# Performance work log

Hardware: AMD Instinct MI355X
Metric: run time of the kernel (lower is better)

## Reference

```python
"""One inference step of a hybrid diffusion / flow-matching backbone (DEPTH trunk layers).

Every layer (same weights for context and latent tokens):
  macaron half-step SwiGLU FFN (residual weight 1/2)
  -> parallel head-group token mixing: ONE combined input projection whose columns are split into
     [S5 diagonal SSM (256 ch) | 2-D neighbourhood attention q,k,v (8 heads x 64) | spatial-gating MLP u,v (256 ch)],
     outputs concatenated into ONE output projection
  -> macaron half-step SwiGLU FFN.
Each sub-layer: pre-RMSNorm, adaLN shift/scale/gate from SiLU(cond) through a per-layer linear map
(cond = c for latent tokens, the learned constant c_ctx for context tokens).

Group (i) context pass: x_prompt (BATCH, SEQ, D_MODEL); context tokens read only context tokens.
Group (ii) denoising step: x_sample (DEC_BATCH, DEC_SEQ, D_MODEL), latent grid row = t // GRID_W,
col = t % GRID_W, conditioning c (DEC_BATCH, D_MODEL), cached context tensors of PAST_LEN tokens.

Cache / state inputs:
  cache_k, cache_v : (DEC_BATCH, DEPTH, PAST_LEN, NA_HEADS, NA_HEAD_DIM)  QK-normed context keys / values
  state_ssm        : (DEC_BATCH, DEPTH, 2, SSM_GROUPS, SSM_STATE, 2)  final context scan state
                     [direction (fwd, bwd), group, state index, (real, imag)]
Returns (y_prompt, y_sample, new_cache_k, new_cache_v, new_state_ssm):
  y_prompt      (BATCH, SEQ, D_MODEL)
  y_sample      (DEC_BATCH, DEC_SEQ, D_MODEL)
  new_cache_k   (BATCH, DEPTH, SEQ, NA_HEADS, NA_HEAD_DIM)
  new_cache_v   (BATCH, DEPTH, SEQ, NA_HEADS, NA_HEAD_DIM)
  new_state_ssm (BATCH, DEPTH, 2, SSM_GROUPS, SSM_STATE, 2)
"""
import math
import jax
import jax.numpy as jnp
from jax import lax
import numpy as np

D_MODEL = 1024
BATCH = 32
SEQ = 256
DEPTH = 2
DEC_BATCH = 4
DEC_SEQ = 4096
PAST_LEN = 256

GRID_W = 64
D_MIX = D_MODEL
SSM_WIDTH = D_MIX // 4
SSM_CH_PER_GROUP = 16
SSM_GROUPS = SSM_WIDTH // SSM_CH_PER_GROUP
SSM_STATE = 64
NA_WIDTH = D_MIX // 2
NA_HEAD_DIM = 64
NA_HEADS = NA_WIDTH // NA_HEAD_DIM
NA_MAX_ROWS = 8
NA_COLS = 16
GM_WIDTH = D_MIX - SSM_WIDTH - NA_WIDTH
GM_GROUPS = 4
GM_CHUNK = 128
D_FF = 2816
N_MOD = 9
IN_COLS = SSM_WIDTH + 3 * NA_WIDTH + 2 * GM_WIDTH
IN_SPLITS = (SSM_WIDTH, SSM_WIDTH + NA_WIDTH, SSM_WIDTH + 2 * NA_WIDTH, SSM_WIDTH + 3 * NA_WIDTH)
ATTN_Q_BLOCK = 128
RMS_EPS = 1e-6
LN_EPS = 1e-5
NEG_INF = -1e30


def rmsnorm(x, g):
    x32 = x.astype(jnp.float32)
    y = x32 * lax.rsqrt(jnp.mean(x32 * x32, axis=-1, keepdims=True) + RMS_EPS)
    return (y * g.astype(jnp.float32)).astype(x.dtype)


def layernorm(x):
    x32 = x.astype(jnp.float32)
    xc = x32 - jnp.mean(x32, axis=-1, keepdims=True)
    var = jnp.mean(xc * xc, axis=-1, keepdims=True)
    return (xc * lax.rsqrt(var + LN_EPS)).astype(x.dtype)


def modulate(h, shift, scale):
    return h * (1.0 + scale) + shift


def swiglu_ffn(h, w_in, w_out):
    gate, up = jnp.split(h @ w_in, 2, axis=-1)
    return (jax.nn.silu(gate) * up) @ w_out


def adaln(cond, w_ada, b_ada):
    mod = jax.nn.silu(cond) @ w_ada + b_ada
    return mod.reshape(cond.shape[0], N_MOD, D_MODEL)


def _linear_recurrence(e1, e2):
    a1, b1 = e1
    a2, b2 = e2
    return a1 * a2, a2 * b1 + b2


def ssm_mixer(x_ssm, lp, init_state):
    '''S5-style bidirectional diagonal SSM. x_ssm (B, L, SSM_WIDTH).
    init_state None (context: zero start, returns final states) or (B, 2, G, P, 2).'''
    f32 = jnp.float32
    b_, seq_len, _ = x_ssm.shape
    u = x_ssm.astype(f32).reshape(b_, seq_len, SSM_GROUPS, SSM_CH_PER_GROUP)
    uc = u.astype(jnp.complex64)
    y = lp['ssm_d'].astype(f32).reshape(SSM_GROUPS, SSM_CH_PER_GROUP) * u
    finals = []
    for d in range(2):
        reverse = d == 1
        lam = lax.complex(lp['ssm_lambda_re'][d].astype(f32), lp['ssm_lambda_im'][d].astype(f32))
        dt = jnp.exp(lp['ssm_log_dt'][d].astype(f32))[:, None]
        lbar = jnp.exp(lam * dt)
        b_mat = lax.complex(lp['ssm_b_re'][d].astype(f32), lp['ssm_b_im'][d].astype(f32))
        bbar = ((lbar - 1.0) / lam)[..., None] * b_mat
        c_mat = lax.complex(lp['ssm_c_re'][d].astype(f32), lp['ssm_c_im'][d].astype(f32))
        bu = jnp.einsum('gpc,blgc->blgp', bbar, uc)
        if init_state is not None:
            s0 = lax.complex(init_state[:, d, ..., 0].astype(f32), init_state[:, d, ..., 1].astype(f32))
            edge = seq_len - 1 if reverse else 0
            bu = bu.at[:, edge].add(lbar * s0)
        a = jnp.broadcast_to(lbar, bu.shape)
        _, s = lax.associative_scan(_linear_recurrence, (a, bu), axis=1, reverse=reverse)
        y = y + jnp.real(jnp.einsum('gcp,blgp->blgc', c_mat, s))
        if init_state is None:
            fin = s[:, 0] if reverse else s[:, seq_len - 1]
            finals.append(jnp.stack([jnp.real(fin), jnp.imag(fin)], axis=-1))
    y = jax.nn.gelu(y.reshape(b_, seq_len, SSM_WIDTH))
    y = y * jax.nn.sigmoid(y @ lp['ssm_glu_w'].astype(f32) + lp['ssm_glu_b'].astype(f32))
    final_state = jnp.stack(finals, axis=1) if init_state is None else None
    return y.astype(x_ssm.dtype), final_state


def dense_attention(q, k, v):
    '''Context-only softmax attention, 128-query blocks. q, k, v (B, S, H, Dh) -> (B, S, H*Dh).'''
    b_, s_len, h_, dh = q.shape
    nb = s_len // ATTN_Q_BLOCK
    qb = jnp.moveaxis(q.reshape(b_, nb, ATTN_Q_BLOCK, h_, dh), 1, 0)
    scale = dh ** -0.5

    def block(qi):
        s = jnp.einsum('bqhd,bkhd->bhqk', qi, k).astype(jnp.float32) * scale
        p = jax.nn.softmax(s, axis=-1).astype(v.dtype)
        return jnp.einsum('bhqk,bkhd->bqhd', p, v)

    out = lax.map(block, qb)
    return jnp.moveaxis(out, 0, 1).reshape(b_, s_len, h_ * dh)


def neighbourhood_attention(q, k, v, k_ctx, v_ctx, rpb):
    '''2-D neighbourhood attention over the latent grid plus all context keys in one softmax.
    q, k, v (B, L, H, Dh); k_ctx, v_ctx (B, P, H, Dh); rpb (H, 2*NA_MAX_ROWS-1, 2*NA_COLS-1).'''
    b_, seq_len, h_, dh = q.shape
    rows = seq_len // GRID_W
    kh = min(NA_MAX_ROWS, rows)
    kw = NA_COLS
    kb = 2 * kw
    nb = GRID_W // kw
    qcol = np.arange(GRID_W).reshape(nb, kw)
    kc0 = np.clip(np.arange(nb) * kw - kw // 2, 0, GRID_W - kb)
    kcol = kc0[:, None] + np.arange(kb)[None, :]
    cs = np.clip(qcol - kw // 2, 0, GRID_W - kw)
    win = (kcol[:, None, :] >= cs[:, :, None]) & (kcol[:, None, :] < cs[:, :, None] + kw)
    dc = np.clip(kcol[:, None, :] - qcol[:, :, None], -(kw - 1), kw - 1) + (kw - 1)
    bias_c = rpb[:, :, dc]
    q_g = q.reshape(b_, rows, GRID_W, h_, dh)
    k_g = k.reshape(b_, rows, GRID_W, h_, dh)
    v_g = v.reshape(b_, rows, GRID_W, h_, dh)
    scale = dh ** -0.5

    def row_block(r):
        rs = jnp.clip(r - kh // 2, 0, rows - kh)
        k_blk = lax.dynamic_slice_in_dim(k_g, rs, kh, axis=1)[:, :, kcol]
        v_blk = lax.dynamic_slice_in_dim(v_g, rs, kh, axis=1)[:, :, kcol]
        q_r = lax.dynamic_index_in_dim(q_g, r, axis=1, keepdims=False).reshape(b_, nb, kw, h_, dh)
        s_win = jnp.einsum('bnqhd,bknchd->bhnqkc', q_r, k_blk).astype(jnp.float32) * scale
        dr = rs + jnp.arange(kh) - r + (NA_MAX_ROWS - 1)
        bias = jnp.transpose(jnp.take(bias_c, dr, axis=1), (0, 2, 3, 1, 4))
        s_win = jnp.where(win[None, None, :, :, None, :], s_win + bias[None].astype(jnp.float32), NEG_INF)
        s_ctx = jnp.einsum('bnqhd,bkhd->bhnqk', q_r, k_ctx).astype(jnp.float32) * scale
        logits = jnp.concatenate([s_win.reshape(b_, h_, nb, kw, kh * kb), s_ctx], axis=-1)
        p = jax.nn.softmax(logits, axis=-1).astype(v.dtype)
        p_win = p[..., :kh * kb].reshape(b_, h_, nb, kw, kh, kb)
        p_ctx = p[..., kh * kb:]
        o = jnp.einsum('bhnqkc,bknchd->bnqhd', p_win, v_blk) + jnp.einsum('bhnqk,bkhd->bnqhd', p_ctx, v_ctx)
        return o.reshape(b_, GRID_W, h_, dh)

    out = lax.map(row_block, jnp.arange(rows))
    return jnp.moveaxis(out, 0, 1).reshape(b_, seq_len, h_ * dh)


def spatial_gating(uv, ws, bs):
    '''gMLP spatial gating on chunks of 128 positions. uv (B, L, 2*GM_WIDTH); ws (G, 128, 128); bs (G, 128).'''
    b_, seq_len, _ = uv.shape
    u, v = jnp.split(jax.nn.gelu(uv), 2, axis=-1)
    v = layernorm(v)
    vc = v.reshape(b_, seq_len // GM_CHUNK, GM_CHUNK, GM_GROUPS, GM_WIDTH // GM_GROUPS)
    sp = jnp.einsum('gij,bnjgc->bnigc', ws, vc) + jnp.transpose(bs)[:, :, None]
    return u * sp.reshape(b_, seq_len, GM_WIDTH)


def token_mixing(h, lp, ctx_kv, ssm_init):
    b_, seq_len, _ = h.shape
    x_ssm, q, k, v, uv = jnp.split(h @ lp['w_in'], IN_SPLITS, axis=-1)
    y_ssm, ssm_final = ssm_mixer(x_ssm, lp, ssm_init)
    q = rmsnorm(q.reshape(b_, seq_len, NA_HEADS, NA_HEAD_DIM), lp['na_q_norm'])
    k = rmsnorm(k.reshape(b_, seq_len, NA_HEADS, NA_HEAD_DIM), lp['na_k_norm'])
    v = v.reshape(b_, seq_len, NA_HEADS, NA_HEAD_DIM)
    if ctx_kv is None:
        y_na = dense_attention(q, k, v)
    else:
        y_na = neighbourhood_attention(q, k, v, ctx_kv[0], ctx_kv[1], lp['na_rpb'])
    y_gm = spatial_gating(uv, lp['gm_ws'], lp['gm_bs'])
    out = jnp.concatenate([y_ssm, y_na, y_gm], axis=-1) @ lp['w_out']
    ctx_state = (k, v, ssm_final) if ctx_kv is None else None
    return out, ctx_state


def trunk_layer(x, mod, lp, ctx_kv, ssm_init):
    mod = mod.astype(x.dtype)
    sh1, sc1, g1, sh2, sc2, g2, sh3, sc3, g3 = [mod[:, i][:, None, :] for i in range(N_MOD)]
    h = modulate(rmsnorm(x, lp['norm_ffn1']), sh1, sc1)
    x = x + 0.5 * g1 * swiglu_ffn(h, lp['ffn1_w_in'], lp['ffn1_w_out'])
    h = modulate(rmsnorm(x, lp['norm_mix']), sh2, sc2)
    mix, ctx_state = token_mixing(h, lp, ctx_kv, ssm_init)
    x = x + g2 * mix
    h = modulate(rmsnorm(x, lp['norm_ffn2']), sh3, sc3)
    x = x + 0.5 * g3 * swiglu_ffn(h, lp['ffn2_w_in'], lp['ffn2_w_out'])
    return x, ctx_state


def setup_inputs(seed: int = 0) -> dict:
    key = jax.random.key(seed)
    ks = jax.random.split(key, 40)
    f32 = jnp.float32

    def nrm(k, shape, scale):
        return jax.random.normal(k, shape, f32) * scale

    def gain(k, shape):
        return 1.0 + 0.01 * jax.random.normal(k, shape, f32)

    ssm_shape = (DEPTH, 2, SSM_GROUPS, SSM_STATE)
    n_idx = jnp.arange(SSM_STATE, dtype=f32)
    return {
        'x_prompt': nrm(ks[0], (BATCH, SEQ, D_MODEL), 1.0),
        'x_sample': nrm(ks[1], (DEC_BATCH, DEC_SEQ, D_MODEL), 1.0),
        'c': nrm(ks[2], (DEC_BATCH, D_MODEL), 1.0),
        'cache_k': nrm(ks[3], (DEC_BATCH, DEPTH, PAST_LEN, NA_HEADS, NA_HEAD_DIM), 1.0),
        'cache_v': nrm(ks[4], (DEC_BATCH, DEPTH, PAST_LEN, NA_HEADS, NA_HEAD_DIM), 1.0),
        'state_ssm': nrm(ks[5], (DEC_BATCH, DEPTH, 2, SSM_GROUPS, SSM_STATE, 2), 0.1),
        'c_ctx': nrm(ks[6], (D_MODEL,), 1.0),
        'w_ada': nrm(ks[7], (DEPTH, D_MODEL, N_MOD * D_MODEL), 0.02),
        'b_ada': nrm(ks[8], (DEPTH, N_MOD * D_MODEL), 0.02),
        'norm_ffn1': gain(ks[9], (DEPTH, D_MODEL)),
        'ffn1_w_in': nrm(ks[10], (DEPTH, D_MODEL, 2 * D_FF), D_MODEL ** -0.5),
        'ffn1_w_out': nrm(ks[11], (DEPTH, D_FF, D_MODEL), D_FF ** -0.5),
        'norm_mix': gain(ks[12], (DEPTH, D_MODEL)),
        'w_in': nrm(ks[13], (DEPTH, D_MODEL, IN_COLS), D_MODEL ** -0.5),
        'w_out': nrm(ks[14], (DEPTH, D_MIX, D_MODEL), D_MIX ** -0.5),
        'ssm_lambda_re': -0.5 + nrm(ks[15], ssm_shape, 0.01),
        'ssm_lambda_im': math.pi * n_idx + nrm(ks[16], ssm_shape, 0.01),
        'ssm_log_dt': jax.random.uniform(ks[17], (DEPTH, 2, SSM_GROUPS), f32, math.log(1e-3), math.log(1e-1)),
        'ssm_b_re': nrm(ks[18], (DEPTH, 2, SSM_GROUPS, SSM_STATE, SSM_CH_PER_GROUP), (2 * SSM_CH_PER_GROUP) ** -0.5),
        'ssm_b_im': nrm(ks[19], (DEPTH, 2, SSM_GROUPS, SSM_STATE, SSM_CH_PER_GROUP), (2 * SSM_CH_PER_GROUP) ** -0.5),
        'ssm_c_re': nrm(ks[20], (DEPTH, 2, SSM_GROUPS, SSM_CH_PER_GROUP, SSM_STATE), (2 * SSM_STATE) ** -0.5),
        'ssm_c_im': nrm(ks[21], (DEPTH, 2, SSM_GROUPS, SSM_CH_PER_GROUP, SSM_STATE), (2 * SSM_STATE) ** -0.5),
        'ssm_d': nrm(ks[22], (DEPTH, SSM_WIDTH), 1.0),
        'ssm_glu_w': nrm(ks[23], (DEPTH, SSM_WIDTH, SSM_WIDTH), SSM_WIDTH ** -0.5),
        'ssm_glu_b': nrm(ks[24], (DEPTH, SSM_WIDTH), 0.02),
        'na_q_norm': gain(ks[25], (DEPTH, NA_HEAD_DIM)),
        'na_k_norm': gain(ks[26], (DEPTH, NA_HEAD_DIM)),
        'na_rpb': nrm(ks[27], (DEPTH, NA_HEADS, 2 * NA_MAX_ROWS - 1, 2 * NA_COLS - 1), 0.1),
        'gm_ws': nrm(ks[28], (DEPTH, GM_GROUPS, GM_CHUNK, GM_CHUNK), GM_CHUNK ** -0.5),
        'gm_bs': gain(ks[29], (DEPTH, GM_GROUPS, GM_CHUNK)),
        'norm_ffn2': gain(ks[30], (DEPTH, D_MODEL)),
        'ffn2_w_in': nrm(ks[31], (DEPTH, D_MODEL, 2 * D_FF), D_MODEL ** -0.5),
        'ffn2_w_out': nrm(ks[32], (DEPTH, D_FF, D_MODEL), D_FF ** -0.5),
    }


def reference(x_prompt, x_sample, c, cache_k, cache_v, state_ssm, c_ctx, w_ada, b_ada,
              norm_ffn1, ffn1_w_in, ffn1_w_out, norm_mix, w_in, w_out,
              ssm_lambda_re, ssm_lambda_im, ssm_log_dt, ssm_b_re, ssm_b_im, ssm_c_re, ssm_c_im,
              ssm_d, ssm_glu_w, ssm_glu_b, na_q_norm, na_k_norm, na_rpb, gm_ws, gm_bs,
              norm_ffn2, ffn2_w_in, ffn2_w_out):
    stacked = {
        'norm_ffn1': norm_ffn1, 'ffn1_w_in': ffn1_w_in, 'ffn1_w_out': ffn1_w_out,
        'norm_mix': norm_mix, 'w_in': w_in, 'w_out': w_out,
        'ssm_lambda_re': ssm_lambda_re, 'ssm_lambda_im': ssm_lambda_im, 'ssm_log_dt': ssm_log_dt,
        'ssm_b_re': ssm_b_re, 'ssm_b_im': ssm_b_im, 'ssm_c_re': ssm_c_re, 'ssm_c_im': ssm_c_im,
        'ssm_d': ssm_d, 'ssm_glu_w': ssm_glu_w, 'ssm_glu_b': ssm_glu_b,
        'na_q_norm': na_q_norm, 'na_k_norm': na_k_norm, 'na_rpb': na_rpb,
        'gm_ws': gm_ws, 'gm_bs': gm_bs,
        'norm_ffn2': norm_ffn2, 'ffn2_w_in': ffn2_w_in, 'ffn2_w_out': ffn2_w_out,
    }
    xp = x_prompt
    xs = x_sample
    new_k, new_v, new_s = [], [], []
    for l in range(DEPTH):
        lp = {name: arr[l] for name, arr in stacked.items()}
        mod_ctx = adaln(c_ctx[None, :], w_ada[l], b_ada[l])
        xp, (k_c, v_c, s_c) = trunk_layer(xp, mod_ctx, lp, None, None)
        new_k.append(k_c)
        new_v.append(v_c)
        new_s.append(s_c)
        mod_lat = adaln(c, w_ada[l], b_ada[l])
        xs, _ = trunk_layer(xs, mod_lat, lp, (cache_k[:, l], cache_v[:, l]), state_ssm[:, l])
    new_cache_k = jnp.stack(new_k, axis=1)
    new_cache_v = jnp.stack(new_v, axis=1)
    new_state_ssm = jnp.stack(new_s, axis=1)
    return (xp, xs, new_cache_k, new_cache_v, new_state_ssm)
```

## Files before the change

kernel.hip:

```cpp
#include <hip/hip_runtime.h>
#include <hip/hip_cooperative_groups.h>
#include <cstdio>
#include <cstdint>

typedef unsigned short bf16_t;
namespace {
constexpr int D = 1024, BATCH = 32, SEQ = 256, DEPTH = 2, DB = 4, DSEQ = 4096, PAST = 256;
constexpr int GW = 64, SSMW = 256, NAW = 512, NH = 8, HD = 64, GMW = 256, FF = 2816, NMOD = 9, INC = 2304;
constexpr int SG = 16, SC = 16, SP = 64;
constexpr int MC = BATCH * SEQ, ML = DB * DSEQ, MT = MC + ML;
constexpr size_t MiB = 1u << 20;
constexpr size_t WS_CTL = 0, WS_MOD = 1 * MiB, WS_SSMP = 2 * MiB, WS_CK = 3 * MiB, WS_CVT = 5 * MiB, WS_E = 7 * MiB;
constexpr size_t WS_WSB = 13 * MiB, WS_GLT = 13 * MiB + MiB / 2;
constexpr size_t WS_BMF = 14 * MiB, WS_CFF = 14 * MiB + MiB / 2;
constexpr size_t WS_SHW = MiB + 384 * 1024, WS_ROWSS = 15 * MiB, WS_WN = 15 * MiB + 768 * 1024;
constexpr int SHW_LAYER = 5 * (2 * 2 * FF + INC), SHW_J1 = 5 * 2 * FF, SHW_J2 = 5 * (2 * FF + INC);
constexpr size_t WS_W = 16 * MiB, WS_H = 96 * MiB, WS_ACT = 144 * MiB;
constexpr size_t WS_XSSM = 144 * MiB, WS_Q = 168 * MiB, WS_K = 192 * MiB, WS_VT = 216 * MiB, WS_U = 240 * MiB, WS_VG = 252 * MiB;
constexpr size_t WS_SIN = 264 * MiB, WS_MIX = 276 * MiB, WS_XH2B = 324 * MiB, WS_END = 332 * MiB;
constexpr size_t XH_OUT_OFF = 48 * MiB; constexpr int XH2_SPLIT_PM = 80;
constexpr size_t O_YP = 0, O_YS = (size_t)MC * D, O_CK = (size_t)MT * D, O_CV = O_CK + (size_t)BATCH * DEPTH * SEQ * NAW,
                 O_ST = O_CV + (size_t)BATCH * DEPTH * SEQ * NAW;

__device__ __forceinline__ float bf2f(bf16_t v) { return __uint_as_float(((unsigned)v) << 16); }
__device__ __forceinline__ bf16_t f2bf(float f) { unsigned u = __float_as_uint(f); return (bf16_t)((u + 0x7fffu + ((u >> 16) & 1u)) >> 16); }
__device__ __forceinline__ float silu_f(float x) { return x / (1.f + __expf(-x)); }
__device__ __forceinline__ float gelu_tanh(float x) { const float u = 0.7978845608028654f * (x + 0.044715f * x * x * x); return 0.5f * x * (1.f + tanhf(u)); }
__device__ __forceinline__ int modrow(int m) { return m < MC ? 0 : 1 + (m - MC) / DSEQ; }
__device__ __forceinline__ float wave_sum(float v) {
#pragma unroll
    for (int o = 1; o < 64; o <<= 1) v += __shfl_xor(v, o);
    return v;
}

struct Params {
    const float* in[33];
    float* out;
    unsigned char* ws;
    int ph_lo, ph_hi, rep_mask, pad;
};


template <int OFF> __device__ __forceinline__ unsigned long long karg64() {
    unsigned long long v;
    asm volatile("s_load_dwordx2 %0, %1, %2\n\ts_waitcnt lgkmcnt(0)" : "=s"(v) : "s"(__builtin_amdgcn_kernarg_segment_ptr()), "i"(OFF) : "memory");
    return v;
}
__device__ __forceinline__ int tid_opaque() { int t = threadIdx.x; asm volatile("" : "+v"(t)); return t; }
#define GASP __attribute__((address_space(1)))
#define PIN(i) ((const float*)(const GASP float*)karg64<8 * (i)>())
#define POUT ((float*)(GASP float*)karg64<8 * 33>())
#define PWS ((unsigned char*)(GASP unsigned char*)karg64<8 * 34>())
constexpr int NWAVES = 8, LDS_BYTES = 147456, LDS_CTL_OFF = LDS_BYTES - 64, CW_BAR = 4096, CW_PASSA = 1024, CW_PASSA_TOP = 3200;
constexpr size_t WL_STRIDE = 40 * MiB, WO_W1A = 0, WO_W2A = 11 * MiB, WO_WIN = 16 * MiB + MiB / 2, WO_WOUT = 21 * MiB, WO_W1B = 23 * MiB, WO_W2B = 34 * MiB;
enum { PH_PRO = 0, PH_X0 = 1, PH_F1IN = 2, PH_F1OUT, PH_WIN, PH_MIX1, PH_MIX2, PH_WOUT, PH_F2IN, PH_F2OUT, PH_PER_LAYER = 8 };
constexpr int NPHASES = 2 + DEPTH * PH_PER_LAYER;
constexpr int PROBE_REP_MASK = 0;


namespace pg8 {
#define PG8_LAS __attribute__((address_space(3)))
typedef unsigned short bf16_t;
typedef short bf16x8 __attribute__((ext_vector_type(8)));
typedef float f32x4 __attribute__((ext_vector_type(4)));
typedef unsigned u32x4 __attribute__((ext_vector_type(4)));
constexpr int BM = 256, BK = 64, HALF = 128, HTB = HALF * BK * 2  , STAGE_BYTES = 8 * HTB, NXCD = 8, WGM = 8;

__host__ __device__ __forceinline__ int lds_byte(int r, int c) { const int st = (r >> 4) * 2 + (c >> 5), rr = r & 15, cc = c & 31, ob = rr * 64 + cc * 2; return st * 1024 + (ob ^ (((ob >> 9) & 1) << 5)); }
__host__ __device__ __forceinline__ void stage_rc(int b, int& R, int& C) { const int st = b / 1024, sb = b % 1024, swz = sb ^ (((sb >> 9) & 1) << 5); R = (st >> 1) * 16 + swz / 64; C = (st & 1) * 32 + (swz % 64) / 2; }
__host__ __device__ __forceinline__ int perm32(int rho) { const int n = rho >> 4, i = rho & 15; return 8 * (i >> 2) + 4 * n + (i & 3); }

struct Unit { int pm, pn, mask; };
struct Gemm { const bf16_t* A; const bf16_t* Bt; int M, N, K; };

struct StaticOrder {
    int nM, nN, nwg, G, c;
    __host__ __device__ void init(int M, int N, int G_, int c_) { nM = M / BM; nN = N / BM; nwg = nM * nN; G = G_; c = c_; }
    __host__ __device__ bool next(int i, Unit& u) const {
        const int rfull = nwg / G, left = nwg - rfull * G;
        long L = (long)i * G + c; u.mask = 3;
        if (i == rfull && left > 0 && 2 * left <= G) { if (c >= 2 * left) return false; L = (long)i * G + (c >> 1); u.mask = 1 << (c & 1); }
        if (L >= nwg) return false;
        int wgid = (int)L; { const int q = nwg / NXCD, r = nwg % NXCD, xcd = wgid % NXCD, off = wgid / NXCD; wgid = (xcd < r ? xcd * (q + 1) : r * (q + 1) + (xcd - r) * q) + off; }
        const int nig = WGM * nN, gid = wgid / nig, fm = gid * WGM, gsz = (nM - fm) < WGM ? (nM - fm) : WGM;
        u.pm = fm + ((wgid % nig) % gsz); u.pn = (wgid % nig) / gsz; return true;
    }
    __device__ __forceinline__ void a_ready(const Unit&) const {}
    __device__ __forceinline__ void done(const Unit&) const {}
};
__device__ __forceinline__ unsigned cvt_pk_bf16(float lo, float hi) { unsigned r; asm volatile("v_cvt_pk_bf16_f32 %0, %1, %2" : "=v"(r) : "v"(lo), "v"(hi)); return r; }

__device__ __forceinline__ float silu_fast(float x) { return x * __builtin_amdgcn_rcpf(1.f + __builtin_amdgcn_exp2f(-1.4426950408889634f * x)); }
__device__ __forceinline__ float gelu_fast(float x) {
    const float u2 = 1.5957691216057308f * (x + 0.044715f * x * x * x);
    return x * __builtin_amdgcn_rcpf(1.f + __builtin_amdgcn_exp2f(-1.4426950408889634f * u2));
}
struct EpiFfnIn {
    static constexpr bool PERM = true, AFTER_DRAIN = false;
    int l, second;
    __device__ __forceinline__ void operator()(const f32x4 (&acc)[2][2][4][2], const Unit& u, int wr, int wc, int fr, int fq) const {
        asm volatile("" : "+v"(fr), "+v"(fq));
        unsigned char* ws = PWS; bf16_t* ACT = (bf16_t*)(ws + WS_ACT);
        const float* rowss = (const float*)(ws + WS_ROWSS) + (size_t)(l * 3 + (second ? 2 : 0)) * MT; const float* shw = (const float*)(ws + WS_SHW) + (size_t)l * SHW_LAYER + (second ? SHW_J2 : 0);
        const int row0 = u.pm * 256 + wr * 64 + fr, col0 = u.pn * 128 + wc * 32 + 8 * fq;
        const float* sp = shw + (size_t)modrow(u.pm * 256) * (2 * FF) + u.pn * 256 + wc * 32 + 8 * fq;
        const f32x4 sg0 = *(const f32x4*)sp, sg1 = *(const f32x4*)(sp + 4), su0 = *(const f32x4*)(sp + 128), su1 = *(const f32x4*)(sp + 132);
#pragma unroll
        for (int ai = 0; ai < 2; ++ai) if ((u.mask >> ai) & 1)
#pragma unroll
            for (int m = 0; m < 4; ++m) {
                const int row = row0 + ai * 128 + m * 16;
                const float ri = rsqrtf(rowss[row] * (1.f / D) + 1e-6f);
                const f32x4 g0 = acc[ai][0][m][0] * ri + sg0, g1 = acc[ai][0][m][1] * ri + sg1, u0 = acc[ai][1][m][0] * ri + su0, u1 = acc[ai][1][m][1] * ri + su1;
                u32x4 w;
                w.x = cvt_pk_bf16(silu_fast(g0[0]) * u0[0], silu_fast(g0[1]) * u0[1]); w.y = cvt_pk_bf16(silu_fast(g0[2]) * u0[2], silu_fast(g0[3]) * u0[3]);
                w.z = cvt_pk_bf16(silu_fast(g1[0]) * u1[0], silu_fast(g1[1]) * u1[1]); w.w = cvt_pk_bf16(silu_fast(g1[2]) * u1[2], silu_fast(g1[3]) * u1[3]);
                *(u32x4*)(ACT + (size_t)row * FF + col0) = w;
            }
    }
};
typedef _Float16 f16x8 __attribute__((ext_vector_type(8)));
typedef _Float16 f16x4 __attribute__((ext_vector_type(4)));
typedef float f32x8 __attribute__((ext_vector_type(8)));
struct EpiRes {
    static constexpr bool PERM = true, AFTER_DRAIN = false;
    int l, kind;
    __device__ __forceinline__ void operator()(const f32x4 (&acc)[2][2][4][2], const Unit& u, int wr, int wc, int fr, int fq) const {
        asm volatile("" : "+v"(fr), "+v"(fq));
        unsigned char* ws = PWS; float* X = POUT;
        const int step = l * 3 + kind;
        const bool out_f32 = step == DEPTH * 3 - 1;
        const GASP unsigned char* rp; GASP unsigned char* wp;
        if (out_f32) rp = (const GASP unsigned char*)(u.pm < XH2_SPLIT_PM ? ws + WS_W : ws + WS_XH2B - (size_t)XH2_SPLIT_PM * 256 * D * 2);
        else rp = (const GASP unsigned char*)X + XH_OUT_OFF;
        if (out_f32) wp = (GASP unsigned char*)X;
        else if (step == DEPTH * 3 - 2) wp = (GASP unsigned char*)(u.pm < XH2_SPLIT_PM ? ws + WS_W : ws + WS_XH2B - (size_t)XH2_SPLIT_PM * 256 * D * 2);
        else wp = (GASP unsigned char*)X + XH_OUT_OFF;
        const int row0 = u.pm * 256 + wr * 64 + fr, mr = modrow(u.pm * 256);
        const float fac = kind == 1 ? 1.f : 0.5f;
        const float* gate = (const float*)(ws + WS_MOD) + ((size_t)l * 5 + mr) * NMOD * D + (kind == 0 ? 2 : kind == 1 ? 5 : 8) * D;
        const int nl = kind == 2 ? l + 1 : l, nn = nl * 3 + (kind == 0 ? 1 : kind == 1 ? 2 : 0);
        const bool wn = nl < DEPTH;
        bf16_t* H = (bf16_t*)(ws + WS_H); const float* wnp = (const float*)(ws + WS_WN) + ((size_t)nn * 5 + mr) * D; float* rowss_next = (float*)(ws + WS_ROWSS) + (size_t)nn * MT;
        f32x4 ga[2], gb[2], wa[2], wb[2];
#pragma unroll
        for (int bj = 0; bj < 2; ++bj) {
            const int col = u.pn * 256 + bj * 128 + wc * 32 + 8 * fq;
            ga[bj] = *(const f32x4*)(gate + col) * fac; gb[bj] = *(const f32x4*)(gate + col + 4) * fac;
            wa[bj] = (f32x4){0.f, 0.f, 0.f, 0.f}; wb[bj] = wa[bj];
            if (wn) { wa[bj] = *(const f32x4*)(wnp + col); wb[bj] = *(const f32x4*)(wnp + col + 4); }
        }
#pragma unroll
        for (int ai = 0; ai < 2; ++ai) if ((u.mask >> ai) & 1)
#pragma unroll
            for (int m = 0; m < 4; ++m) {
                const int row = row0 + ai * 128 + m * 16;
                float ssq = 0.f;
#pragma unroll
                for (int bj = 0; bj < 2; ++bj) {
                    const size_t ro = (size_t)row * D + u.pn * 256 + bj * 128 + wc * 32 + 8 * fq;
                    f32x4 x0, x1;
                    { const f32x8 fv = __builtin_convertvector(*(const GASP f16x8*)((const GASP _Float16*)rp + ro), f32x8); x0 = fv.lo; x1 = fv.hi; }
                    x0 += ga[bj] * acc[ai][bj][m][0]; x1 += gb[bj] * acc[ai][bj][m][1];
                    if (out_f32) { GASP float* x = (GASP float*)wp + ro; *(GASP f32x4*)x = x0; *(GASP f32x4*)(x + 4) = x1; }
                    else { f32x8 fv; fv.lo = x0; fv.hi = x1; *(GASP f16x8*)((GASP _Float16*)wp + ro) = __builtin_convertvector(fv, f16x8); }
                    if (wn) {
                        ssq += ((x0[0] * x0[0] + x0[1] * x0[1]) + (x0[2] * x0[2] + x0[3] * x0[3])) + ((x1[0] * x1[0] + x1[1] * x1[1]) + (x1[2] * x1[2] + x1[3] * x1[3]));
                        const f32x4 h0 = x0 * wa[bj], h1 = x1 * wb[bj];
                        u32x4 w; w.x = cvt_pk_bf16(h0[0], h0[1]); w.y = cvt_pk_bf16(h0[2], h0[3]); w.z = cvt_pk_bf16(h1[0], h1[1]); w.w = cvt_pk_bf16(h1[2], h1[3]);
                        *(u32x4*)(H + ro) = w;
                    }
                }
                if (wn) { ssq += __shfl_xor(ssq, 16); ssq += __shfl_xor(ssq, 32); if (fq == 0) (void)__hip_atomic_fetch_add(rowss_next + row, ssq, __ATOMIC_RELAXED, __HIP_MEMORY_SCOPE_AGENT); }
            }
    }
};
struct EpiWin {
    static constexpr bool PERM = true, AFTER_DRAIN = false;
    int l;
    __device__ __forceinline__ void operator()(f32x4 (&acc)[2][2][4][2], const Unit& u, int wr, int wc, int fr, int fq) const {
        asm volatile("" : "+v"(fr), "+v"(fq));
        unsigned char* ws = PWS; float* out = POUT; const float* qn = PIN(25) + l * HD; const float* kn = PIN(26) + l * HD;
        const float* rowss = (const float*)(ws + WS_ROWSS) + (size_t)(l * 3 + 1) * MT; const float* shw = (const float*)(ws + WS_SHW) + (size_t)l * SHW_LAYER + SHW_J1;
        const int row0 = u.pm * 256 + wr * 64 + fr, pn = u.pn;
        {
            const float* sp = shw + (size_t)modrow(u.pm * 256) * INC + pn * 256 + wc * 32 + 8 * fq;
            f32x4 sv[2][2];
#pragma unroll
            for (int bj = 0; bj < 2; ++bj) { sv[bj][0] = *(const f32x4*)(sp + bj * 128); sv[bj][1] = *(const f32x4*)(sp + bj * 128 + 4); }
#pragma unroll
            for (int ai = 0; ai < 2; ++ai) if ((u.mask >> ai) & 1)
#pragma unroll
                for (int m = 0; m < 4; ++m) {
                    const float ri = rsqrtf(rowss[row0 + ai * 128 + m * 16] * (1.f / D) + 1e-6f);
#pragma unroll
                    for (int bj = 0; bj < 2; ++bj) { acc[ai][bj][m][0] = acc[ai][bj][m][0] * ri + sv[bj][0]; acc[ai][bj][m][1] = acc[ai][bj][m][1] * ri + sv[bj][1]; }
                }
        }
        float* XS = (float*)(ws + WS_XSSM); bf16_t* Q = (bf16_t*)(ws + WS_Q); bf16_t* K = (bf16_t*)(ws + WS_K); bf16_t* VT = (bf16_t*)(ws + WS_VT); bf16_t* U = (bf16_t*)(ws + WS_U); bf16_t* VG = (bf16_t*)(ws + WS_VG);
        float* ock = out + O_CK; float* ocv = out + O_CV;
        if (pn == 0) {
#pragma unroll
            for (int ai = 0; ai < 2; ++ai) if ((u.mask >> ai) & 1)
#pragma unroll
                for (int m = 0; m < 4; ++m)
#pragma unroll
                    for (int bj = 0; bj < 2; ++bj) { float* o = XS + (size_t)(row0 + ai * 128 + m * 16) * SSMW + bj * 128 + wc * 32 + 8 * fq;
                        *(f32x4*)o = acc[ai][bj][m][0]; *(f32x4*)(o + 4) = acc[ai][bj][m][1]; }
        } else if (pn <= 4) {
            const bool isk = pn >= 3; const int h = 4 * ((pn - 1) & 1) + wc;
            const float* gn = isk ? kn : qn; bf16_t* O = isk ? K : Q;
            f32x4 gv[2][2];
#pragma unroll
            for (int bj = 0; bj < 2; ++bj)
#pragma unroll
                for (int n = 0; n < 2; ++n) gv[bj][n] = *(const f32x4*)(gn + 32 * bj + 8 * fq + 4 * n);
#pragma unroll
            for (int ai = 0; ai < 2; ++ai) if ((u.mask >> ai) & 1)
#pragma unroll
                for (int m = 0; m < 4; ++m) {
                    float ss = 0.f;
#pragma unroll
                    for (int bj = 0; bj < 2; ++bj)
#pragma unroll
                        for (int n = 0; n < 2; ++n) { const f32x4 v = acc[ai][bj][m][n]; ss += (v[0] * v[0] + v[1] * v[1]) + (v[2] * v[2] + v[3] * v[3]); }
                    ss += __shfl_xor(ss, 16); ss += __shfl_xor(ss, 32);
                    const float rinv = rsqrtf(ss * (1.f / HD) + 1e-6f);
                    const int row = row0 + ai * 128 + m * 16;
#pragma unroll
                    for (int bj = 0; bj < 2; ++bj) {
                        const f32x4 v0 = acc[ai][bj][m][0] * rinv * gv[bj][0], v1 = acc[ai][bj][m][1] * rinv * gv[bj][1];
                        u32x4 w; w.x = cvt_pk_bf16(v0[0], v0[1]); w.y = cvt_pk_bf16(v0[2], v0[3]); w.z = cvt_pk_bf16(v1[0], v1[1]); w.w = cvt_pk_bf16(v1[2], v1[3]);
                        const int d = 32 * bj + 8 * fq;
                        *(u32x4*)(O + (size_t)row * NAW + h * HD + d) = w;
                        if (isk && u.pm < MC / 256) { const int b = row / SEQ, t = row % SEQ; float* o = ock + ((((size_t)b * DEPTH + l) * SEQ + t) * NH + h) * HD + d;
                            *(f32x4*)o = v0; *(f32x4*)(o + 4) = v1; }
                    }
                }
        } else if (pn <= 6) {
            const bool ctx = u.pm < MC / 256;
#pragma unroll
            for (int ai = 0; ai < 2; ++ai) if ((u.mask >> ai) & 1)
#pragma unroll
                for (int m = 0; m < 4; ++m) {
                    const int row = row0 + ai * 128 + m * 16;
                    size_t vb; int Lq; float* oc = nullptr;
                    if (ctx) { const int b = row / SEQ, t = row % SEQ; vb = (size_t)b * NH * HD * SEQ + t; Lq = SEQ; oc = ocv + (((size_t)b * DEPTH + l) * SEQ + t) * NAW; }
                    else { const int r2 = row - MC, b = r2 / DSEQ, t = r2 % DSEQ; vb = (size_t)MC * NAW + (size_t)b * NH * HD * DSEQ + t; Lq = DSEQ; }
#pragma unroll
                    for (int bj = 0; bj < 2; ++bj) {
                        const int cl = (pn - 5) * 256 + bj * 128 + wc * 32 + 8 * fq;
                        const f32x4 v0 = acc[ai][bj][m][0], v1 = acc[ai][bj][m][1];
                        bf16_t* o = VT + vb + (size_t)cl * Lq;
                        o[0] = f2bf(v0[0]); o[(size_t)Lq] = f2bf(v0[1]); o[(size_t)2 * Lq] = f2bf(v0[2]); o[(size_t)3 * Lq] = f2bf(v0[3]);
                        o[(size_t)4 * Lq] = f2bf(v1[0]); o[(size_t)5 * Lq] = f2bf(v1[1]); o[(size_t)6 * Lq] = f2bf(v1[2]); o[(size_t)7 * Lq] = f2bf(v1[3]);
                        if (ctx) { *(f32x4*)(oc + cl) = v0; *(f32x4*)(oc + cl + 4) = v1; }
                    }
                }
        } else {
            bf16_t* O = pn == 7 ? U : VG;
#pragma unroll
            for (int ai = 0; ai < 2; ++ai) if ((u.mask >> ai) & 1)
#pragma unroll
                for (int m = 0; m < 4; ++m)
#pragma unroll
                    for (int bj = 0; bj < 2; ++bj) {
                        const f32x4 v0 = acc[ai][bj][m][0], v1 = acc[ai][bj][m][1];
                        u32x4 w; w.x = cvt_pk_bf16(gelu_fast(v0[0]), gelu_fast(v0[1])); w.y = cvt_pk_bf16(gelu_fast(v0[2]), gelu_fast(v0[3]));
                        w.z = cvt_pk_bf16(gelu_fast(v1[0]), gelu_fast(v1[1])); w.w = cvt_pk_bf16(gelu_fast(v1[2]), gelu_fast(v1[3]));
                        *(u32x4*)(O + (size_t)(row0 + ai * 128 + m * 16) * GMW + bj * 128 + wc * 32 + 8 * fq) = w;
                    }
        }
    }
};

template <class Epi, class Sched, bool ALIGN_EPI = false, bool SP2 = false>
__device__ __forceinline__ void gemm_phase(PG8_LAS unsigned char* lds, const Gemm g, const Sched& S, const Epi& E) {
    const int tid = tid_opaque(), wid = __builtin_amdgcn_readfirstlane(tid >> 6), lane = tid & 63, wr = wid >> 2, wc = wid & 3, fr = lane & 15, fq = lane >> 4;
    const int K = g.K, nt = K / BK;
    unsigned voffA[2], voffB[2];
#pragma unroll
    for (int i = 0; i < 2; ++i) { int R, C; stage_rc(tid * 16 + i * 8192, R, C); const int Rb = Epi::PERM ? ((R & ~31) + perm32(R & 31)) : R;
        voffA[i] = (unsigned)(R * K + C) * 2u; voffB[i] = (unsigned)(Rb * K + C) * 2u; }
    const size_t kstep = (size_t)(BK * 2);
    const size_t hstep = (size_t)HALF * K * 2;
    const size_t tstep = 2 * hstep;
    const unsigned ldsw = (unsigned)wid * 1024u;
    const int aoff = lds_byte(wr * 64 + fr, fq * 8), boff = lds_byte(wc * 32 + fr, fq * 8);
#define PG8_SA(b, h) (((b) * 2 + (h)) * HTB)
#define PG8_SB(b, h) ((4 + (b) * 2 + (h)) * HTB)
#define PG8_STAGE(bufoff, gbase, voff) do { _Pragma("unroll") for (int _i = 0; _i < 2; ++_i) \
        __builtin_amdgcn_global_load_lds((const unsigned*)((const char*)(gbase) + (voff)[_i]), (PG8_LAS unsigned*)(lds + (bufoff) + ldsw + _i * 8192), 16, 0, 0); } while (0)
#define PG8_LDA(dst, b, h) do { _Pragma("unroll") for (int m = 0; m < 4; ++m) _Pragma("unroll") for (int k = 0; k < 2; ++k) dst[m][k] = *(const PG8_LAS bf16x8*)(lds + PG8_SA(b, h) + aoff + m * 2048 + k * 1024); } while (0)
#define PG8_LDB(dst, b, h) do { _Pragma("unroll") for (int n = 0; n < 2; ++n) _Pragma("unroll") for (int k = 0; k < 2; ++k) dst[n][k] = *(const PG8_LAS bf16x8*)(lds + PG8_SB(b, h) + boff + n * 2048 + k * 1024); } while (0)
#define PG8_MMA(ai, bj, At, Bt) do { __builtin_amdgcn_s_setprio(1); _Pragma("unroll") for (int m = 0; m < 4; ++m) _Pragma("unroll") for (int n = 0; n < 2; ++n) _Pragma("unroll") for (int k = 0; k < 2; ++k) \
        acc[ai][bj][m][n] = __builtin_amdgcn_mfma_f32_16x16x32_bf16(Bt[n][k], At[m][k], acc[ai][bj][m][n], 0, 0, 0); __builtin_amdgcn_s_setprio(0); } while (0)
#define PG8_WAIT_V(n) asm volatile("s_waitcnt vmcnt(" #n ")" ::: "memory")
#define PG8_WAIT_L(n) asm volatile("s_waitcnt lgkmcnt(" #n ")" ::: "memory")
#define PG8_BAR __builtin_amdgcn_s_barrier()
#define PG8_SCHED __builtin_amdgcn_sched_barrier(0)
    Unit cur, nxt; int ui = 0;
    if (!S.next(0, cur)) return;
    f32x4 acc[2][2][4][2];
#pragma unroll
    for (int a = 0; a < 2; ++a)
#pragma unroll
        for (int b = 0; b < 2; ++b)
#pragma unroll
            for (int m = 0; m < 4; ++m)
#pragma unroll
                for (int n = 0; n < 2; ++n) acc[a][b][m][n] = (f32x4){0.f, 0.f, 0.f, 0.f};
    bf16x8 At[4][2], B0[2][2], B1[2][2];
    const char* cA = (const char*)g.A + (size_t)cur.pm * tstep; const char* cB = (const char*)g.Bt + (size_t)cur.pn * tstep;
    S.a_ready(cur);
    if constexpr (SP2) {
        PG8_STAGE(PG8_SB(0, 0), cB, voffB); PG8_STAGE(PG8_SB(0, 1), cB + hstep, voffB); PG8_STAGE(PG8_SA(0, 0), cA, voffA); PG8_STAGE(PG8_SA(0, 1), cA + hstep, voffA);
        if (wr == 1) PG8_BAR;
        PG8_WAIT_V(2); PG8_BAR;
        PG8_STAGE(PG8_SB(1, 0), cB + kstep, voffB); PG8_STAGE(PG8_SA(1, 0), cA + kstep, voffA); PG8_STAGE(PG8_SB(1, 1), cB + hstep + kstep, voffB);
        PG8_WAIT_V(6); PG8_BAR;
    } else {
        PG8_STAGE(PG8_SB(0, 0), cB, voffB); PG8_STAGE(PG8_SA(0, 0), cA, voffA); PG8_STAGE(PG8_SB(0, 1), cB + hstep, voffB); PG8_STAGE(PG8_SA(0, 1), cA + hstep, voffA);
        if (wr == 1) PG8_BAR;
        PG8_WAIT_V(4); PG8_BAR;
        PG8_STAGE(PG8_SB(1, 0), cB + kstep, voffB); PG8_STAGE(PG8_SA(1, 0), cA + kstep, voffA); PG8_STAGE(PG8_SB(1, 1), cB + hstep + kstep, voffB);
        PG8_WAIT_V(6); PG8_BAR;
    }
    for (;;) {
        const bool has_next = S.next(ui + 1, nxt);
        const char* nA = has_next ? (const char*)g.A + (size_t)nxt.pm * tstep : cA; const char* nB = has_next ? (const char*)g.Bt + (size_t)nxt.pn * tstep : cB;
        for (int t = 0; t < nt; t += 2) {
            const bool last = (t == nt - 2);
            const char* a1 = cA + (size_t)(t + 1) * kstep;
            const char* a2 = last ? nA : cA + (size_t)(t + 2) * kstep; const char* b2 = last ? nB : cB + (size_t)(t + 2) * kstep;
            const char* a3 = a2 + kstep; const char* b3 = b2 + kstep;
            if (last && has_next) S.a_ready(nxt);
            if constexpr (SP2) {
            PG8_LDB(B0, 0, 0); PG8_LDB(B1, 0, 1); PG8_SCHED; if (cur.mask & 1) PG8_LDA(At, 0, 0); PG8_STAGE(PG8_SA(1, 1), a1 + hstep, voffA);
            PG8_WAIT_V(8); PG8_WAIT_L(0); PG8_BAR; if (cur.mask & 1) { PG8_MMA(0, 0, At, B0); PG8_MMA(0, 1, At, B1); } PG8_BAR; PG8_SCHED;
            if (cur.mask & 2) PG8_LDA(At, 0, 1); PG8_STAGE(PG8_SB(0, 0), b2, voffB); PG8_STAGE(PG8_SB(0, 1), b2 + hstep, voffB); PG8_STAGE(PG8_SA(0, 0), a2, voffA);
            PG8_WAIT_V(8); PG8_WAIT_L(0); PG8_BAR; if (cur.mask & 2) { PG8_MMA(1, 0, At, B0); PG8_MMA(1, 1, At, B1); } PG8_BAR; PG8_SCHED;
            PG8_LDB(B0, 1, 0); PG8_LDB(B1, 1, 1); PG8_SCHED; if (cur.mask & 1) PG8_LDA(At, 1, 0); PG8_STAGE(PG8_SA(0, 1), a2 + hstep, voffA);
            PG8_WAIT_V(8); PG8_WAIT_L(0); PG8_BAR; if (cur.mask & 1) { PG8_MMA(0, 0, At, B0); PG8_MMA(0, 1, At, B1); } PG8_BAR; PG8_SCHED;
            if (cur.mask & 2) PG8_LDA(At, 1, 1); PG8_STAGE(PG8_SB(1, 0), b3, voffB); PG8_STAGE(PG8_SB(1, 1), b3 + hstep, voffB); PG8_STAGE(PG8_SA(1, 0), a3, voffA);
            PG8_WAIT_V(8); PG8_WAIT_L(0); PG8_BAR; if (cur.mask & 2) { PG8_MMA(1, 0, At, B0); PG8_MMA(1, 1, At, B1); } PG8_BAR; PG8_SCHED;
            } else {
            PG8_LDB(B0, 0, 0); PG8_SCHED; PG8_LDA(At, 0, 0); PG8_STAGE(PG8_SA(1, 1), a1 + hstep, voffA);
            PG8_WAIT_L(8); PG8_BAR; PG8_WAIT_L(0); PG8_MMA(0, 0, At, B0); PG8_BAR; PG8_SCHED;
            PG8_LDB(B1, 0, 1); PG8_STAGE(PG8_SB(0, 0), b2, voffB);
            PG8_BAR; PG8_WAIT_L(0); PG8_MMA(0, 1, At, B1); PG8_BAR;
            PG8_LDA(At, 0, 1); PG8_STAGE(PG8_SA(0, 0), a2, voffA);
            PG8_BAR; PG8_WAIT_L(0); PG8_MMA(1, 0, At, B0); PG8_BAR; PG8_SCHED;
            PG8_STAGE(PG8_SB(0, 1), b2 + hstep, voffB);
            PG8_WAIT_V(6); PG8_BAR; PG8_MMA(1, 1, At, B1); PG8_BAR;
            PG8_LDB(B0, 1, 0); PG8_SCHED; PG8_LDA(At, 1, 0); PG8_STAGE(PG8_SA(0, 1), a2 + hstep, voffA);
            PG8_WAIT_L(8); PG8_BAR; PG8_WAIT_L(0); PG8_MMA(0, 0, At, B0); PG8_BAR; PG8_SCHED;
            PG8_LDB(B1, 1, 1); PG8_STAGE(PG8_SB(1, 0), b3, voffB);
            PG8_BAR; PG8_WAIT_L(0); PG8_MMA(0, 1, At, B1); PG8_BAR;
            PG8_LDA(At, 1, 1); PG8_STAGE(PG8_SA(1, 0), a3, voffA);
            PG8_BAR; PG8_WAIT_L(0); PG8_MMA(1, 0, At, B0); PG8_BAR; PG8_SCHED;
            PG8_STAGE(PG8_SB(1, 1), b3 + hstep, voffB);
            PG8_WAIT_V(6); PG8_BAR; PG8_MMA(1, 1, At, B1); PG8_BAR;
            }
        }
        if constexpr (ALIGN_EPI) { if (wr == 0) PG8_BAR; }
        if constexpr (!Epi::AFTER_DRAIN) { E(acc, cur, wr, wc, fr, fq); S.done(cur); }
        if (!has_next) break;
#pragma unroll
        for (int a = 0; a < 2; ++a)
#pragma unroll
            for (int b = 0; b < 2; ++b)
#pragma unroll
                for (int m = 0; m < 4; ++m)
#pragma unroll
                    for (int n = 0; n < 2; ++n) acc[a][b][m][n] = (f32x4){0.f, 0.f, 0.f, 0.f};
        cur = nxt; cA = nA; cB = nB; ++ui;
        if constexpr (ALIGN_EPI) { if (wr == 1) PG8_BAR; }
    }
    PG8_WAIT_V(0);
    if constexpr (!ALIGN_EPI) { if (wr == 0) PG8_BAR; }
    PG8_BAR;
    if constexpr (Epi::AFTER_DRAIN) { E.fused(acc, cur, wr, wc, fr, fq, lds, wid, lane); S.done(cur); }
#undef PG8_SA
#undef PG8_SB
#undef PG8_STAGE
#undef PG8_LDA
#undef PG8_LDB
#undef PG8_MMA
#undef PG8_WAIT_V
#undef PG8_WAIT_L
#undef PG8_BAR
#undef PG8_SCHED
}

}

#define LAS __attribute__((address_space(3)))

__device__ __forceinline__ void transpose_item(const float* W, int K, int N, bf16_t* WT, int k0, int ns0, int nd0, LAS float* scr, int lane) {
    float v[32];
    const float* wp = W + (size_t)(k0 + (lane >> 5)) * N + ns0 + (lane & 31);
#pragma unroll
    for (int i = 0; i < 32; ++i) v[i] = wp[(size_t)(2 * i) * N];
#pragma unroll
    for (int i = 0; i < 32; ++i) scr[(2 * i + (lane >> 5)) * 33 + (lane & 31)] = v[i];
    asm volatile("s_waitcnt lgkmcnt(0)" ::: "memory");
    const int c = lane & 7;
#pragma unroll
    for (int j = 0; j < 4; ++j) { const int n = (lane >> 3) + 8 * j; const LAS float* s = scr + (8 * c) * 33 + n;
        pg8::u32x4 o; o.x = pg8::cvt_pk_bf16(s[0 * 33], s[1 * 33]); o.y = pg8::cvt_pk_bf16(s[2 * 33], s[3 * 33]); o.z = pg8::cvt_pk_bf16(s[4 * 33], s[5 * 33]); o.w = pg8::cvt_pk_bf16(s[6 * 33], s[7 * 33]);
        *(pg8::u32x4*)(WT + (size_t)(nd0 + n) * K + k0 + 8 * c) = o; }
    asm volatile("s_waitcnt lgkmcnt(0)" ::: "memory");
}
__device__ __forceinline__ void prologue_phase(LAS unsigned char* lds, int vcu, int G) {
    const int tid = tid_opaque(), lane = tid & 63, wave = __builtin_amdgcn_readfirstlane(tid >> 6);
    {
        LAS float* sc = (LAS float*)lds;
        LAS float* red = (LAS float*)(lds + 20480);
        const float* cctx = PIN(6); const float* cc = PIN(2);
        for (int i = tid; i < 5 * D; i += NWAVES * 64) { const int r = i / D, k = i % D; const float v = r == 0 ? cctx[k] : cc[(r - 1) * D + k]; sc[i] = v / (1.f + __expf(-v)); }
        __syncthreads();
        constexpr int KQ = 16, NBLK = NMOD * D / 128, NIT = DEPTH * NBLK * KQ;
        int it0 = (int)((long)vcu * NIT / G); const int it1 = (int)((long)(vcu + 1) * NIT / G);
        while (it0 < it1) {
            const int blk = it0 / KQ, ke = it1 < (blk + 1) * KQ ? it1 : (blk + 1) * KQ, nk = ke - it0;
            const int l = blk / NBLK, n0 = (blk % NBLK) * 128, kbeg = (it0 % KQ) * (D / KQ);
            const float* w = PIN(7) + (size_t)l * D * NMOD * D + n0 + (lane & 31) * 4;
            const int kb = kbeg + wave * (nk * 8) + (lane >> 5), nl = nk * 4;
            pg8::f32x4 a[5];
#pragma unroll
            for (int r = 0; r < 5; ++r) a[r] = (pg8::f32x4){0.f, 0.f, 0.f, 0.f};
#pragma unroll 1
            for (int i0 = 0; i0 < nl; i0 += 12) {
                pg8::f32x4 wv[12];
#pragma unroll
                for (int i = 0; i < 12; ++i) { const int ii = i0 + i < nl ? i0 + i : nl - 1; wv[i] = *(const pg8::f32x4*)(w + (size_t)(kb + 2 * ii) * NMOD * D); }
#pragma unroll
                for (int i = 0; i < 12; ++i) { const bool ok = i0 + i < nl; const int k = kb + 2 * (ok ? i0 + i : nl - 1);
#pragma unroll
                    for (int r = 0; r < 5; ++r) a[r] += wv[i] * (ok ? sc[r * D + k] : 0.f); }
            }
#pragma unroll
            for (int r = 0; r < 5; ++r) {
#pragma unroll
                for (int e = 0; e < 4; ++e) a[r][e] += __shfl_xor(a[r][e], 32);
                if (lane < 32) *(LAS pg8::f32x4*)(red + (wave * 5 + r) * 128 + lane * 4) = a[r]; }
            __syncthreads();
            const float* bada = PIN(8); float* modo = (float*)(PWS + WS_MOD);
            for (int o = tid; o < 5 * 128; o += NWAVES * 64) { const int r = o / 128, c = o % 128; float s = kbeg == 0 ? bada[l * NMOD * D + n0 + c] : 0.f;
#pragma unroll
                for (int w8 = 0; w8 < 8; ++w8) s += red[(w8 * 5 + r) * 128 + c];
                (void)__hip_atomic_fetch_add(modo + ((size_t)l * 5 + r) * NMOD * D + n0 + c, s, __ATOMIC_RELAXED, __HIP_MEMORY_SCOPE_AGENT); }
            __syncthreads();
            it0 = ke;
        }
        __syncthreads();
    }
    {
        LAS float* scr = (LAS float*)(lds + wave * 16384);
        const int gw = vcu * NWAVES + wave, NGW = G * NWAVES;
        constexpr int I_FIN = (D / 64) * (2 * FF / 32), I_FOUT = (FF / 64) * (D / 32), I_WIN = (D / 64) * (INC / 32), I_WOUT = (D / 64) * (D / 32);
        constexpr int I_LAYER = 2 * I_FIN + 2 * I_FOUT + I_WIN + I_WOUT;
        for (int it = gw; it < DEPTH * I_LAYER; it += NGW) {
            const int l = it / I_LAYER; int r = it % I_LAYER;
            unsigned char* wl = PWS + WS_W + (size_t)l * WL_STRIDE;
            int which = 0;
            if (r >= I_FIN) { r -= I_FIN; which = 1; if (r >= I_FOUT) { r -= I_FOUT; which = 2; if (r >= I_WIN) { r -= I_WIN; which = 3; if (r >= I_WOUT) { r -= I_WOUT; which = 4; if (r >= I_FIN) { r -= I_FIN; which = 5; } } } } }
            if (which == 0 || which == 4) {
                const float* W = (which == 0 ? PIN(10) : PIN(31)) + (size_t)l * D * 2 * FF; bf16_t* WT = (bf16_t*)(wl + (which == 0 ? WO_W1A : WO_W1B));
                const int nblk = 2 * FF / 32, kb = r / nblk, nd0 = (r % nblk) * 32; const int pn = nd0 / 256, c = nd0 % 256, bj = c / 128, x = c % 128;
                transpose_item(W, D, 2 * FF, WT, kb * 64, bj * FF + 128 * pn + x, nd0, scr, lane);
            } else if (which == 1 || which == 5) {
                const float* W = (which == 1 ? PIN(11) : PIN(32)) + (size_t)l * FF * D; bf16_t* WT = (bf16_t*)(wl + (which == 1 ? WO_W2A : WO_W2B));
                const int nblk = D / 32, kb = r / nblk, nd0 = (r % nblk) * 32;
                transpose_item(W, FF, D, WT, kb * 64, nd0, nd0, scr, lane);
            } else if (which == 2) {
                const float* W = PIN(13) + (size_t)l * D * INC; bf16_t* WT = (bf16_t*)(wl + WO_WIN);
                const int nblk = INC / 32, kb = r / nblk, nd0 = (r % nblk) * 32; const int pn = nd0 / 256, c = nd0 % 256;
                int ns0 = nd0; if (pn >= 1 && pn <= 4) { const int bj = c / 128, wc = (c % 128) / 32; ns0 = 256 * pn + 64 * wc + 32 * bj; }
                transpose_item(W, D, INC, WT, kb * 64, ns0, nd0, scr, lane);
            } else {
                const float* W = PIN(14) + (size_t)l * D * D; bf16_t* WT = (bf16_t*)(wl + WO_WOUT);
                const int nblk = D / 32, kb = r / nblk, nd0 = (r % nblk) * 32;
                transpose_item(W, D, D, WT, kb * 64, nd0, nd0, scr, lane);
            }
        }
    }
    const int gt = vcu * (NWAVES * 64) + tid, NGT = G * NWAVES * 64;
    const int gtr = (G - 1 - vcu) * (NWAVES * 64) + tid;
    {
        constexpr int NSLOT = DEPTH * 4 * 128 * 128, CTOT = DB * DEPTH * PAST * NH * HD;
        static_assert(DEPTH * SSMW * SSMW == NSLOT && CTOT == 8 * NSLOT && DEPTH * 3 * MT <= 2 * NSLOT, "slot loop layout");
        const float* gws = PIN(28); bf16_t* wsb = (bf16_t*)(PWS + WS_WSB); const float* glw = PIN(23); bf16_t* glt = (bf16_t*)(PWS + WS_GLT); float* rs = (float*)(PWS + WS_ROWSS);
        const float* cki = PIN(3); const float* cvi = PIN(4); bf16_t* cko = (bf16_t*)(PWS + WS_CK); bf16_t* cvo = (bf16_t*)(PWS + WS_CVT);
        for (int sl = gt; sl < NSLOT; sl += NGT) {
            const float w0 = gws[sl];
            const int gk = sl % SSMW, gn = (sl / SSMW) % SSMW, gl = sl / (SSMW * SSMW);
            const float g0 = glw[((size_t)gl * SSMW + gk) * SSMW + gn];
            float kv[8], vv[8];
#pragma unroll
            for (int j = 0; j < 8; ++j) { kv[j] = cki[sl + j * NSLOT]; vv[j] = cvi[sl + j * NSLOT]; }
            wsb[sl] = f2bf(w0); glt[sl] = f2bf(g0);
            rs[sl] = 0.f; if (sl + NSLOT < DEPTH * 3 * MT) rs[sl + NSLOT] = 0.f;
#pragma unroll
            for (int j = 0; j < 8; ++j) { const int idx = sl + j * NSLOT;
                const int d = idx % HD, h = (idx / HD) % NH, t = (idx / (HD * NH)) % PAST, l = (idx / (HD * NH * PAST)) % DEPTH, b = idx / (HD * NH * PAST * DEPTH);
                cko[((((size_t)l * DB + b) * NH + h) * PAST + t) * HD + d] = f2bf(kv[j]);
                cvo[((((size_t)l * DB + b) * NH + h) * HD + d) * PAST + t] = f2bf(vv[j]); }
        }
    }
    for (int idx = gtr; idx < DEPTH * 2 * SG * SP; idx += NGT) {
        const int g = (idx / SP) % SG, ld = idx / (SP * SG);
        const float lre = PIN(15)[idx], lim = PIN(16)[idx];
        const float dt = expf(PIN(17)[ld * SG + g]);
        const float er = expf(lre * dt); float sn, cs; sincosf(lim * dt, &sn, &cs);
        const float br = er * cs, bi = er * sn;
        const float nr = br - 1.f, ni = bi, den = lre * lre + lim * lim;
        const float cr = (nr * lre + ni * lim) / den, ci = (ni * lre - nr * lim) / den;
        float2* lb = (float2*)(PWS + WS_SSMP); float2* bb = (float2*)(PWS + WS_SSMP + 64 * 1024);
        lb[idx] = make_float2(br, bi);
        const float* bre = PIN(18); const float* bim = PIN(19);
        float bxr[SC], bxi[SC];
#pragma unroll
        for (int c = 0; c < SC; ++c) { const float xr = bre[(size_t)idx * SC + c], xi = bim[(size_t)idx * SC + c];
            bxr[c] = cr * xr - ci * xi; bxi[c] = cr * xi + ci * xr; bb[(size_t)idx * SC + c] = make_float2(bxr[c], bxi[c]); }
        const int pp = idx % SP; pg8::u32x4* bmf = (pg8::u32x4*)(PWS + WS_BMF) + ((size_t)(idx / SP) * 8 + pp / 8) * 64;
#pragma unroll
        for (int part = 0; part < 2; ++part)
#pragma unroll
            for (int q4 = 0; q4 < 4; ++q4) { const int c0 = 8 * (q4 & 1); pg8::u32x4 w;
                w.x = pg8::cvt_pk_bf16(part ? bxi[c0 + 0] : bxr[c0 + 0], part ? bxi[c0 + 1] : bxr[c0 + 1]); w.y = pg8::cvt_pk_bf16(part ? bxi[c0 + 2] : bxr[c0 + 2], part ? bxi[c0 + 3] : bxr[c0 + 3]);
                w.z = pg8::cvt_pk_bf16(part ? bxi[c0 + 4] : bxr[c0 + 4], part ? bxi[c0 + 5] : bxr[c0 + 5]); w.w = pg8::cvt_pk_bf16(part ? bxi[c0 + 6] : bxr[c0 + 6], part ? bxi[c0 + 7] : bxr[c0 + 7]);
                bmf[16 * q4 + 2 * (pp % 8) + part] = w; }
    }
    {
        const float* cre0 = PIN(20); const float* cim0 = PIN(21); pg8::u32x4* cff = (pg8::u32x4*)(PWS + WS_CFF);
        for (int idx = gtr; idx < DEPTH * 2 * SG * 4 * 64; idx += NGT) {
            const int ln = idx & 63, ks = (idx >> 6) & 3, ldg = idx >> 8, rr = ln & 15, qq = ln >> 4;
            const float* a = cre0 + ((size_t)ldg * SC + rr) * SP + 16 * ks + 4 * qq; const float* b = cim0 + ((size_t)ldg * SC + rr) * SP + 16 * ks + 4 * qq;
            pg8::u32x4 w; w.x = pg8::cvt_pk_bf16(a[0], -b[0]); w.y = pg8::cvt_pk_bf16(a[1], -b[1]); w.z = pg8::cvt_pk_bf16(a[2], -b[2]); w.w = pg8::cvt_pk_bf16(a[3], -b[3]);
            cff[idx] = w;
        }
    }
}
__device__ __forceinline__ void x0_phase(int vcu, int G) {
    const int tid = tid_opaque(), lane = tid & 63, wave = __builtin_amdgcn_readfirstlane(tid >> 6);
    const int gw = vcu * NWAVES + wave, NGW = G * NWAVES;
    const float* modb = (const float*)(PWS + WS_MOD);
    {
        const float* gain = PIN(9); const float* xp = PIN(0); const float* xs = PIN(1); bf16_t* Hb = (bf16_t*)(PWS + WS_H); float* rs = (float*)(PWS + WS_ROWSS);
        for (int row = gw; row < MT; row += NGW) {
            const float* src = row < MC ? xp + (size_t)row * D : xs + (size_t)(row - MC) * D;
            const float* sc = modb + (size_t)modrow(row) * NMOD * D + 1 * D;
            float4 v[4]; float ss = 0.f;
#pragma unroll
            for (int j = 0; j < 4; ++j) { v[j] = ((const float4*)src)[lane + 64 * j]; ss += v[j].x * v[j].x + v[j].y * v[j].y + v[j].z * v[j].z + v[j].w * v[j].w; }
            ss = wave_sum(ss);
            if (lane == 0) rs[row] = ss;
            bf16_t* Hr = Hb + (size_t)row * D; _Float16* Xr = (_Float16*)((unsigned char*)POUT + XH_OUT_OFF) + (size_t)row * D;
#pragma unroll
            for (int j = 0; j < 4; ++j) {
                const int c0 = (lane + 64 * j) * 4;
                { pg8::f32x4 xv; xv[0] = v[j].x; xv[1] = v[j].y; xv[2] = v[j].z; xv[3] = v[j].w; *(pg8::f16x4*)(Xr + c0) = __builtin_convertvector(xv, pg8::f16x4); }
                const float4 g4 = *(const float4*)(gain + c0), s4 = *(const float4*)(sc + c0);
                uint2 o;
                o.x = pg8::cvt_pk_bf16(v[j].x * g4.x * (1.f + s4.x), v[j].y * g4.y * (1.f + s4.y));
                o.y = pg8::cvt_pk_bf16(v[j].z * g4.z * (1.f + s4.z), v[j].w * g4.w * (1.f + s4.w));
                *(uint2*)(Hr + c0) = o;
            }
        }
    }
    {
        float* wn = (float*)(PWS + WS_WN);
        const int gt = vcu * (NWAVES * 64) + tid, NGT = G * NWAVES * 64;
        for (int idx = gt; idx < DEPTH * 3 * 5 * D; idx += NGT) {
            const int c = idx % D, mr = (idx / D) % 5, j = (idx / (5 * D)) % 3, l = idx / (15 * D);
            const float g = (j == 0 ? PIN(9) : j == 1 ? PIN(12) : PIN(30))[l * D + c];
            wn[idx] = g * (1.f + modb[((size_t)l * 5 + mr) * NMOD * D + (3 * j + 1) * D + c]);
        }
    }
    {
        float* shw = (float*)(PWS + WS_SHW);
        constexpr int TPL = (2 * 2 * FF + INC) / 16;
        const int r = lane & 15, q4 = lane >> 4;
        for (int it = gw; it < DEPTH * TPL; it += NGW) {
            const int l = it / TPL, t = it % TPL;
            int j, n0, N; size_t wo;
            if (t < 2 * FF / 16) { j = 0; n0 = t * 16; wo = WO_W1A; N = 2 * FF; } else if (t < (2 * FF + INC) / 16) { j = 1; n0 = (t - 2 * FF / 16) * 16; wo = WO_WIN; N = INC; } else { j = 2; n0 = (t - (2 * FF + INC) / 16) * 16; wo = WO_W1B; N = 2 * FF; }
            const bf16_t* wt = (const bf16_t*)(PWS + WS_W + (size_t)l * WL_STRIDE + wo) + (size_t)(n0 + r) * D + 8 * q4;
            const float* sh = modb + ((size_t)l * 5 + (r < 5 ? r : 4)) * NMOD * D + (3 * j) * D + 8 * q4;
            const bool valid = r < 5;
            pg8::f32x4 ah = (pg8::f32x4){0.f, 0.f, 0.f, 0.f}, al = ah;
#pragma unroll 4
            for (int ks = 0; ks < 32; ++ks) {
                const pg8::bf16x8 b = *(const pg8::bf16x8*)(wt + 32 * ks);
                const pg8::f32x4 s0 = *(const pg8::f32x4*)(sh + 32 * ks), s1 = *(const pg8::f32x4*)(sh + 32 * ks + 4);
                const float sv[8] = {s0[0], s0[1], s0[2], s0[3], s1[0], s1[1], s1[2], s1[3]};
                unsigned hw[4], lw[4];
#pragma unroll
                for (int i = 0; i < 4; ++i) { const unsigned hp = pg8::cvt_pk_bf16(sv[2 * i], sv[2 * i + 1]);
                    const unsigned lp = pg8::cvt_pk_bf16(sv[2 * i] - __uint_as_float(hp << 16), sv[2 * i + 1] - __uint_as_float(hp & 0xffff0000u));
                    hw[i] = valid ? hp : 0u; lw[i] = valid ? lp : 0u; }
                pg8::u32x4 hv, lv; hv.x = hw[0]; hv.y = hw[1]; hv.z = hw[2]; hv.w = hw[3]; lv.x = lw[0]; lv.y = lw[1]; lv.z = lw[2]; lv.w = lw[3];
                ah = __builtin_amdgcn_mfma_f32_16x16x32_bf16(__builtin_bit_cast(pg8::bf16x8, hv), b, ah, 0, 0, 0);
                al = __builtin_amdgcn_mfma_f32_16x16x32_bf16(__builtin_bit_cast(pg8::bf16x8, lv), b, al, 0, 0, 0);
            }
            const pg8::f32x4 sum = ah + al;
            float* o = shw + (size_t)l * SHW_LAYER + (j == 0 ? 0 : j == 1 ? SHW_J1 : SHW_J2) + n0 + r;
            if (q4 == 0) { o[0] = sum[0]; o[(size_t)N] = sum[1]; o[(size_t)2 * N] = sum[2]; o[(size_t)3 * N] = sum[3]; }
            else if (q4 == 1) o[(size_t)4 * N] = sum[0];
        }
    }
}
typedef short bf16x8 __attribute__((ext_vector_type(8)));
typedef float f32x4 __attribute__((ext_vector_type(4)));
typedef unsigned u32x4 __attribute__((ext_vector_type(4)));
typedef float f32x2 __attribute__((ext_vector_type(2)));
typedef unsigned u32x2 __attribute__((ext_vector_type(2)));
constexpr float QK_SCALE_LOG2E = 0.125f * 1.4426950408889634f;
constexpr int AK_STRIDE = 72, AV_STRIDE = 264, ATT_V_OFF = 256 * AK_STRIDE * 2, ATT_B_OFF = ATT_V_OFF + 64 * AV_STRIDE * 2;
__device__ __forceinline__ bf16x8 ldg8(const bf16_t* p) { return *(const bf16x8*)p; }
__device__ __forceinline__ void softmax_pv_step(const f32x4 sa, const f32x4 sb, float& m, float& lsum, f32x4 (&o)[4], const bf16x8 (&vf)[4]) {
    const float mx8 = fmaxf(fmaxf(fmaxf(sa[0], sa[1]), fmaxf(sa[2], sa[3])), fmaxf(fmaxf(sb[0], sb[1]), fmaxf(sb[2], sb[3])));
    if (__builtin_amdgcn_ballot_w64(mx8 > m + 8.f) != 0ull) {
        float mx = fmaxf(mx8, __shfl_xor(mx8, 16)); mx = fmaxf(mx, __shfl_xor(mx, 32));
        const float mn = fmaxf(m, mx), alpha = __builtin_amdgcn_exp2f(m - mn); m = mn; lsum *= alpha;
#pragma unroll
        for (int dt = 0; dt < 4; ++dt) o[dt] = o[dt] * alpha;
    }
    float p[8];
#pragma unroll
    for (int i = 0; i < 4; ++i) { p[i] = __builtin_amdgcn_exp2f(sa[i] - m); p[4 + i] = __builtin_amdgcn_exp2f(sb[i] - m); }
    lsum += ((p[0] + p[1]) + (p[2] + p[3])) + ((p[4] + p[5]) + (p[6] + p[7]));
    u32x4 pw; pw.x = pg8::cvt_pk_bf16(p[0], p[1]); pw.y = pg8::cvt_pk_bf16(p[2], p[3]); pw.z = pg8::cvt_pk_bf16(p[4], p[5]); pw.w = pg8::cvt_pk_bf16(p[6], p[7]);
    const bf16x8 pf = __builtin_bit_cast(bf16x8, pw);
#pragma unroll
    for (int dt = 0; dt < 4; ++dt) o[dt] = __builtin_amdgcn_mfma_f32_16x16x32_bf16(vf[dt], pf, o[dt], 0, 0, 0);
}
__device__ __forceinline__ void softmax_pv_step2(const f32x4 sa, const f32x4 sb, float& m, float& lsum, f32x4 (&o)[4], const bf16x8 (&vf)[4],
                                                 const f32x4 ta, const f32x4 tb, float& m2, float& l2, f32x4 (&o2)[4], const bf16x8 (&vf2)[4]) {
    const float mx8 = fmaxf(fmaxf(fmaxf(sa[0], sa[1]), fmaxf(sa[2], sa[3])), fmaxf(fmaxf(sb[0], sb[1]), fmaxf(sb[2], sb[3])));
    const float nx8 = fmaxf(fmaxf(fmaxf(ta[0], ta[1]), fmaxf(ta[2], ta[3])), fmaxf(fmaxf(tb[0], tb[1]), fmaxf(tb[2], tb[3])));
    if (__builtin_amdgcn_ballot_w64(mx8 > m + 8.f || nx8 > m2 + 8.f) != 0ull) {
        float mx = fmaxf(mx8, __shfl_xor(mx8, 16)); mx = fmaxf(mx, __shfl_xor(mx, 32));
        float nx = fmaxf(nx8, __shfl_xor(nx8, 16)); nx = fmaxf(nx, __shfl_xor(nx, 32));
        const float mn = fmaxf(m, mx), alpha = __builtin_amdgcn_exp2f(m - mn); m = mn; lsum *= alpha;
        const float nn = fmaxf(m2, nx), beta = __builtin_amdgcn_exp2f(m2 - nn); m2 = nn; l2 *= beta;
#pragma unroll
        for (int dt = 0; dt < 4; ++dt) { o[dt] = o[dt] * alpha; o2[dt] = o2[dt] * beta; }
    }
    float p[8], q[8];
#pragma unroll
    for (int i = 0; i < 4; ++i) { p[i] = __builtin_amdgcn_exp2f(sa[i] - m); p[4 + i] = __builtin_amdgcn_exp2f(sb[i] - m); q[i] = __builtin_amdgcn_exp2f(ta[i] - m2); q[4 + i] = __builtin_amdgcn_exp2f(tb[i] - m2); }
    lsum += ((p[0] + p[1]) + (p[2] + p[3])) + ((p[4] + p[5]) + (p[6] + p[7]));
    l2 += ((q[0] + q[1]) + (q[2] + q[3])) + ((q[4] + q[5]) + (q[6] + q[7]));
    u32x4 pw; pw.x = pg8::cvt_pk_bf16(p[0], p[1]); pw.y = pg8::cvt_pk_bf16(p[2], p[3]); pw.z = pg8::cvt_pk_bf16(p[4], p[5]); pw.w = pg8::cvt_pk_bf16(p[6], p[7]);
    u32x4 qw; qw.x = pg8::cvt_pk_bf16(q[0], q[1]); qw.y = pg8::cvt_pk_bf16(q[2], q[3]); qw.z = pg8::cvt_pk_bf16(q[4], q[5]); qw.w = pg8::cvt_pk_bf16(q[6], q[7]);
    const bf16x8 pf = __builtin_bit_cast(bf16x8, pw), qf = __builtin_bit_cast(bf16x8, qw);
#pragma unroll
    for (int dt = 0; dt < 4; ++dt) { o[dt] = __builtin_amdgcn_mfma_f32_16x16x32_bf16(vf[dt], pf, o[dt], 0, 0, 0); o2[dt] = __builtin_amdgcn_mfma_f32_16x16x32_bf16(vf2[dt], qf, o2[dt], 0, 0, 0); }
}
__device__ __forceinline__ void qk_tiles(const bf16x8 a0, const bf16x8 a1, const bf16x8 b0, const bf16x8 b1, const bf16x8 (&qf)[2], f32x4& sa, f32x4& sb) {
    sa = (f32x4){0.f, 0.f, 0.f, 0.f}; sb = (f32x4){0.f, 0.f, 0.f, 0.f};
    sa = __builtin_amdgcn_mfma_f32_16x16x32_bf16(a0, qf[0], sa, 0, 0, 0); sa = __builtin_amdgcn_mfma_f32_16x16x32_bf16(a1, qf[1], sa, 0, 0, 0);
    sb = __builtin_amdgcn_mfma_f32_16x16x32_bf16(b0, qf[0], sb, 0, 0, 0); sb = __builtin_amdgcn_mfma_f32_16x16x32_bf16(b1, qf[1], sb, 0, 0, 0);
}
__device__ __forceinline__ void attn_stage_kv(LAS unsigned char* lds, const bf16_t* ksrc, int krs, const bf16_t* vsrc, int tid) {
    LAS bf16_t* kl = (LAS bf16_t*)lds; LAS bf16_t* vl = (LAS bf16_t*)(lds + ATT_V_OFF);
    bf16x8 kr[4], vr[4];
#pragma unroll
    for (int i = 0; i < 4; ++i) { const int c = tid + NWAVES * 64 * i, row = c >> 3, part = c & 7; kr[i] = ldg8(ksrc + (size_t)row * krs + part * 8); }
#pragma unroll
    for (int i = 0; i < 4; ++i) { const int c = tid + NWAVES * 64 * i, d = c >> 5, part = c & 31; vr[i] = ldg8(vsrc + (size_t)d * 256 + part * 8); }
#pragma unroll
    for (int i = 0; i < 4; ++i) { const int c = tid + NWAVES * 64 * i, row = c >> 3, part = c & 7; *(LAS bf16x8*)(kl + row * AK_STRIDE + part * 8) = kr[i]; }
#pragma unroll
    for (int i = 0; i < 4; ++i) { const int c = tid + NWAVES * 64 * i, d = c >> 5, part = c & 31; *(LAS bf16x8*)(vl + d * AV_STRIDE + part * 8) = vr[i]; }
}
__device__ __forceinline__ void attn_lds_logits(const LAS unsigned char* lds, int k0, const bf16x8 (&qf)[2], f32x4& sa, f32x4& sb, bf16x8 (&vf)[4], int r, int q4) {
    const LAS bf16_t* ka = (const LAS bf16_t*)lds + (k0 + 8 * (r >> 2) + (r & 3)) * AK_STRIDE + 8 * q4;
    const LAS bf16_t* vl = (const LAS bf16_t*)(lds + ATT_V_OFF) + r * AV_STRIDE + 8 * q4 + k0;
    const bf16x8 a0 = *(const LAS bf16x8*)ka, a1 = *(const LAS bf16x8*)(ka + 32), b0 = *(const LAS bf16x8*)(ka + 4 * AK_STRIDE), b1 = *(const LAS bf16x8*)(ka + 4 * AK_STRIDE + 32);
#pragma unroll
    for (int dt = 0; dt < 4; ++dt) vf[dt] = *(const LAS bf16x8*)(vl + dt * 16 * AV_STRIDE);
    qk_tiles(a0, a1, b0, b1, qf, sa, sb);
    sa = sa * QK_SCALE_LOG2E; sb = sb * QK_SCALE_LOG2E;
}
__device__ __forceinline__ void attn_lds_block(const LAS unsigned char* lds, int k0, const bf16x8 (&qf)[2], float& m, float& lsum, f32x4 (&o)[4], int r, int q4) {
    const LAS bf16_t* ka = (const LAS bf16_t*)lds + (k0 + 8 * (r >> 2) + (r & 3)) * AK_STRIDE + 8 * q4;
    const LAS bf16_t* vl = (const LAS bf16_t*)(lds + ATT_V_OFF) + r * AV_STRIDE + 8 * q4 + k0;
    const bf16x8 a0 = *(const LAS bf16x8*)ka, a1 = *(const LAS bf16x8*)(ka + 32), b0 = *(const LAS bf16x8*)(ka + 4 * AK_STRIDE), b1 = *(const LAS bf16x8*)(ka + 4 * AK_STRIDE + 32);
    bf16x8 vf[4];
#pragma unroll
    for (int dt = 0; dt < 4; ++dt) vf[dt] = *(const LAS bf16x8*)(vl + dt * 16 * AV_STRIDE);
    f32x4 sa, sb; qk_tiles(a0, a1, b0, b1, qf, sa, sb);
    sa = sa * QK_SCALE_LOG2E; sb = sb * QK_SCALE_LOG2E;
    softmax_pv_step(sa, sb, m, lsum, o, vf);
}
__device__ __forceinline__ void attn_merge(float& m, float& lsum, f32x4 (&o)[4], const float m2, const float l2, const f32x4 (&o2)[4]) {
    const float mn = fmaxf(m, m2), fa = __builtin_amdgcn_exp2f(m - mn), fb = __builtin_amdgcn_exp2f(m2 - mn);
    m = mn; lsum = lsum * fa + l2 * fb;
#pragma unroll
    for (int dt = 0; dt < 4; ++dt) o[dt] = o[dt] * fa + o2[dt] * fb;
}
__device__ __forceinline__ void attn_store(bf16_t* orow, float lsum, const f32x4 (&o)[4]) {
    lsum += __shfl_xor(lsum, 16); lsum += __shfl_xor(lsum, 32);
    const float inv = 1.f / lsum;
#pragma unroll
    for (int dt = 0; dt < 4; ++dt) { uint2 w; w.x = pg8::cvt_pk_bf16(o[dt][0] * inv, o[dt][1] * inv); w.y = pg8::cvt_pk_bf16(o[dt][2] * inv, o[dt][3] * inv); *(uint2*)(orow + 16 * dt) = w; }
}
__device__ __forceinline__ void attn_ctx_phase(LAS unsigned char* lds, int vcu, int G) {
    const int tid = tid_opaque(), lane = tid & 63, wave = __builtin_amdgcn_readfirstlane(tid >> 6), r = lane & 15, q4 = lane >> 4;
    const bf16_t* Q = (const bf16_t*)(PWS + WS_Q); const bf16_t* K = (const bf16_t*)(PWS + WS_K); const bf16_t* VT = (const bf16_t*)(PWS + WS_VT);
    bf16_t* MIX = (bf16_t*)(PWS + WS_MIX);
    for (int it = vcu; it < BATCH * NH; it += G) {
        const int h = it % NH, b = it / NH;
        static_assert(SEQ / 16 == 2 * NWAVES, "two tasks per wave");
        bf16x8 qa[2][2];
#pragma unroll
        for (int ti = 0; ti < 2; ++ti) { const size_t rq = (size_t)b * SEQ + (wave + ti * NWAVES) * 16 + r; qa[ti][0] = ldg8(Q + rq * NAW + h * HD + 8 * q4); qa[ti][1] = ldg8(Q + rq * NAW + h * HD + 32 + 8 * q4); }
        __syncthreads();
        attn_stage_kv(lds, K + (size_t)b * SEQ * NAW + h * HD, NAW, VT + (size_t)(b * NH + h) * HD * SEQ, tid);
        __syncthreads();
#pragma unroll
        for (int ti = 0; ti < 2; ++ti) {
            const int task = wave + ti * NWAVES;
            const size_t rowq = (size_t)b * SEQ + task * 16 + r;
            bf16x8 qf[2];
            qf[0] = qa[ti][0]; qf[1] = qa[ti][1];
            f32x4 o[4]; float m = -1e30f, lsum = 0.f;
#pragma unroll
            for (int dt = 0; dt < 4; ++dt) o[dt] = (f32x4){0.f, 0.f, 0.f, 0.f};
            f32x4 o2[4]; float m2 = -1e30f, l2 = 0.f;
#pragma unroll
            for (int dt = 0; dt < 4; ++dt) o2[dt] = (f32x4){0.f, 0.f, 0.f, 0.f};
#pragma unroll
            for (int i = 0; i < 4; ++i) { f32x4 sa, sb, ta, tb; bf16x8 v1[4], v2[4];
                attn_lds_logits(lds, 32 * i, qf, sa, sb, v1, r, q4); attn_lds_logits(lds, 128 + 32 * i, qf, ta, tb, v2, r, q4);
                softmax_pv_step2(sa, sb, m, lsum, o, v1, ta, tb, m2, l2, o2, v2); }
            attn_merge(m, lsum, o, m2, l2, o2);
            attn_store(MIX + rowq * D + SSMW + h * HD + 4 * q4, lsum, o);
        }
    }
    __syncthreads();
}
constexpr int NAV_STRIDE = 520, NA_WV_OFF = 512 * AK_STRIDE * 2, NA_WB_OFF = NA_WV_OFF + 64 * NAV_STRIDE * 2;
static_assert(NA_WB_OFF + 15 * 32 * 4 <= LDS_CTL_OFF && ATT_V_OFF + 64 * AV_STRIDE * 2 <= NA_WB_OFF, "NA lds map");
__device__ __forceinline__ void na_stage_window(LAS unsigned char* lds, const bf16_t* kg, const bf16_t* vg, int row0, int nrows, int tid) {
    LAS bf16_t* kl = (LAS bf16_t*)lds; LAS bf16_t* vl = (LAS bf16_t*)(lds + NA_WV_OFF);
    const int ntok = nrows * 64;
    {
        bf16x8 kr[8];
#pragma unroll
        for (int i = 0; i < 8; ++i) { const int c = tid + NWAVES * 64 * i, part = c & 7; int tok = c >> 3; tok = tok < ntok ? tok : ntok - 1; kr[i] = ldg8(kg + (size_t)(row0 * GW + tok) * NAW + part * 8); }
#pragma unroll
        for (int i = 0; i < 8; ++i) { const int c = tid + NWAVES * 64 * i, tok = c >> 3, part = c & 7; if (tok < ntok) *(LAS bf16x8*)(kl + tok * AK_STRIDE + part * 8) = kr[i]; }
    }
    {
        bf16x8 vr[8];
#pragma unroll
        for (int i = 0; i < 8; ++i) { const int c = tid + NWAVES * 64 * i, d = c >> 6; int part = c & 63; part = part * 8 < ntok ? part : (ntok >> 3) - 1; vr[i] = ldg8(vg + (size_t)d * DSEQ + row0 * GW + part * 8); }
#pragma unroll
        for (int i = 0; i < 8; ++i) { const int c = tid + NWAVES * 64 * i, d = c >> 6, part = c & 63; if (part * 8 < ntok) *(LAS bf16x8*)(vl + d * NAV_STRIDE + part * 8) = vr[i]; }
    }
}
__device__ __forceinline__ void attn_na_phase(LAS unsigned char* lds, int l, int vcu, int G) {
    const int tid = tid_opaque(), lane = tid & 63, wave = __builtin_amdgcn_readfirstlane(tid >> 6), r = lane & 15, q4 = lane >> 4;
    const bf16_t* Q = (const bf16_t*)(PWS + WS_Q); const bf16_t* K = (const bf16_t*)(PWS + WS_K); const bf16_t* VT = (const bf16_t*)(PWS + WS_VT);
    bf16_t* MIX = (bf16_t*)(PWS + WS_MIX);
    const float* rpb_l = PIN(27) + (size_t)l * NH * 15 * 31;
    const int koff = 8 * (r >> 2) + (r & 3);
    constexpr int NT = 2, IR = 2 * NT;
    const int nb = wave & 3, rl0 = wave >> 2;
    const int qcol = nb * 16 + r;
    int kc0 = nb * 16 - 8; kc0 = kc0 < 0 ? 0 : (kc0 > GW - 32 ? GW - 32 : kc0);
    int cs = qcol - 8; cs = cs < 0 ? 0 : (cs > GW - 16 ? GW - 16 : cs);
    int bidx[8];
#pragma unroll
    for (int i = 0; i < 8; ++i) { const int kcol = kc0 + 8 * q4 + i; const bool valid = kcol >= cs && kcol < cs + 16;
        int dc = kcol - qcol + 15; dc = dc < 0 ? 0 : (dc > 30 ? 30 : dc); bidx[i] = valid ? dc : 31; }
    for (int it = vcu; it < DB * NH * (GW / IR); it += G) {
        const int rg = it % (GW / IR), h = (it / (GW / IR)) % NH, b = it / ((GW / IR) * NH);
        const int R0 = rg * IR;
        int lo = R0 - 4; lo = lo < 0 ? 0 : (lo > GW - 8 ? GW - 8 : lo);
        int hi = R0 + IR - 1 - 4; hi = (hi < 0 ? 0 : (hi > GW - 8 ? GW - 8 : hi)) + 7;
        const bf16_t* kg = K + ((size_t)MC + (size_t)b * DSEQ) * NAW + h * HD;
        const bf16_t* vg = VT + (size_t)MC * NAW + (size_t)(b * NH + h) * HD * DSEQ;
        const bf16_t* qbase = Q + ((size_t)MC + (size_t)b * DSEQ + (R0 + rl0) * GW + qcol) * NAW + h * HD + 8 * q4;
        bf16x8 qa[NT][2];
#pragma unroll
        for (int t = 0; t < NT; ++t) { qa[t][0] = ldg8(qbase + (size_t)t * 2 * GW * NAW); qa[t][1] = ldg8(qbase + (size_t)t * 2 * GW * NAW + 32); }
        __syncthreads();
        attn_stage_kv(lds, (const bf16_t*)(PWS + WS_CK) + (((size_t)l * DB + b) * NH + h) * PAST * HD, HD, (const bf16_t*)(PWS + WS_CVT) + (((size_t)l * DB + b) * NH + h) * HD * PAST, tid);
        if (tid < 15 * 32) { const int dr = tid >> 5, dc = tid & 31; ((LAS float*)(lds + NA_WB_OFF))[tid] = dc < 31 ? rpb_l[(size_t)h * 15 * 31 + dr * 31 + dc] * 1.4426950408889634f : -1e30f; }
        __syncthreads();
        f32x4 o[NT][4]; float m[NT], ls[NT];
#pragma unroll
        for (int t = 0; t < NT; ++t) {
            bf16x8 qf[2]; qf[0] = qa[t][0]; qf[1] = qa[t][1];
            m[t] = -1e30f; ls[t] = 0.f;
#pragma unroll
            for (int dt = 0; dt < 4; ++dt) o[t][dt] = (f32x4){0.f, 0.f, 0.f, 0.f};
#pragma unroll 2
            for (int k0 = 0; k0 < PAST; k0 += 32) { f32x4 sa, sb; bf16x8 v1[4];
                attn_lds_logits(lds, k0, qf, sa, sb, v1, r, q4);
                softmax_pv_step(sa, sb, m[t], ls[t], o[t], v1); }
            __builtin_amdgcn_sched_barrier(0);
        }
        const LAS float* btab = (const LAS float*)(lds + NA_WB_OFF);
#pragma unroll 1
        for (int pass = 0; pass < 2; ++pass) {
            const int base = lo + 8 * pass, nrows = pass == 0 ? 8 : hi - (lo + 8) + 1;
            __syncthreads();
            na_stage_window(lds, kg, vg, base, nrows, tid);
            __syncthreads();
#pragma unroll
            for (int t = 0; t < NT; ++t) {
                const int row = R0 + rl0 + 2 * t;
                bf16x8 qf[2]; qf[0] = qa[t][0]; qf[1] = qa[t][1];
                int rs = row - 4; rs = rs < 0 ? 0 : (rs > GW - 8 ? GW - 8 : rs);
#pragma unroll 1
                for (int sl = 0; sl < nrows; ++sl) {
                    const int wr = base + sl;
                    if (wr < rs || wr >= rs + 8) continue;
                    const LAS bf16_t* ka = (const LAS bf16_t*)lds + (sl * GW + kc0 + koff) * AK_STRIDE + 8 * q4;
                    const LAS bf16_t* vl = (const LAS bf16_t*)(lds + NA_WV_OFF) + r * NAV_STRIDE + sl * GW + kc0 + 8 * q4;
                    const bf16x8 a0 = *(const LAS bf16x8*)ka, a1 = *(const LAS bf16x8*)(ka + 32), b0 = *(const LAS bf16x8*)(ka + 4 * AK_STRIDE), b1 = *(const LAS bf16x8*)(ka + 4 * AK_STRIDE + 32);
                    bf16x8 vf[4];
#pragma unroll
                    for (int dt = 0; dt < 4; ++dt) vf[dt] = *(const LAS bf16x8*)(vl + dt * 16 * NAV_STRIDE);
                    f32x4 sa, sb; qk_tiles(a0, a1, b0, b1, qf, sa, sb);
                    const LAS float* brow = btab + (wr - row + 7) * 32;
#pragma unroll
                    for (int i = 0; i < 4; ++i) { sa[i] = fmaf(sa[i], QK_SCALE_LOG2E, brow[bidx[i]]); sb[i] = fmaf(sb[i], QK_SCALE_LOG2E, brow[bidx[4 + i]]); }
                    softmax_pv_step(sa, sb, m[t], ls[t], o[t], vf);
                }
                __builtin_amdgcn_sched_barrier(0);
            }
        }
#pragma unroll
        for (int t = 0; t < NT; ++t) {
            const size_t rowq = (size_t)MC + (size_t)b * DSEQ + (R0 + rl0 + 2 * t) * GW + qcol;
            attn_store(MIX + rowq * D + SSMW + h * HD + 4 * q4, ls[t], o[t]);
        }
    }
    __syncthreads();
}
constexpr int GT_STRIDE = 136;
template <int GLO, int GHI>
__device__ __forceinline__ void gate_item(LAS unsigned char* lds, int l, int it, int tid, int wave, int r, int q4) {
    LAS bf16_t* vt = (LAS bf16_t*)lds;
    const bf16_t* VG = (const bf16_t*)(PWS + WS_VG); const bf16_t* U = (const bf16_t*)(PWS + WS_U);
    const bf16_t* wsb = (const bf16_t*)(PWS + WS_WSB) + (size_t)l * 4 * 128 * 128;
    const float* bs = PIN(29) + (size_t)l * 4 * 128;
    bf16_t* MIX = (bf16_t*)(PWS + WS_MIX);
    {
        const size_t base = (size_t)it * 128;
        const int i = wave * 16 + r;
        bf16x8 bfrag[4][4];
#pragma unroll
        for (int g = GLO; g < GHI; ++g)
#pragma unroll
            for (int ks = 0; ks < 4; ++ks) bfrag[g][ks] = ldg8(wsb + ((size_t)g * 128 + i) * 128 + 8 * q4 + 32 * ks);
        uint2 uu[4][4]; float bsv[4];
#pragma unroll
        for (int g = GLO; g < GHI; ++g) { bsv[g] = bs[g * 128 + i];
#pragma unroll
            for (int ct = 0; ct < 4; ++ct) uu[g][ct] = *(const uint2*)(U + (base + i) * GMW + g * 64 + ct * 16 + 4 * q4); }
        __syncthreads();
        {
            const int t = tid >> 2, qc = tid & 3;
            const u32x4* vr = (const u32x4*)(VG + (base + t) * GMW + 64 * qc);
            u32x4 raw[8];
#pragma unroll
            for (int j = 0; j < 8; ++j) raw[j] = vr[j];
            float x[64]; float sm = 0.f;
#pragma unroll
            for (int j = 0; j < 8; ++j)
#pragma unroll
                for (int e = 0; e < 4; ++e) { x[8 * j + 2 * e] = __uint_as_float(raw[j][e] << 16); x[8 * j + 2 * e + 1] = __uint_as_float(raw[j][e] & 0xffff0000u); sm += x[8 * j + 2 * e] + x[8 * j + 2 * e + 1]; }
            sm += __shfl_xor(sm, 1); sm += __shfl_xor(sm, 2);
            const float mean = sm * (1.f / GMW);
            float sq = 0.f;
#pragma unroll
            for (int c = 0; c < 64; ++c) { x[c] -= mean; sq += x[c] * x[c]; }
            sq += __shfl_xor(sq, 1); sq += __shfl_xor(sq, 2);
            const float rstd = rsqrtf(sq * (1.f / GMW) + 1e-5f);
            if (qc >= GLO && qc < GHI) {
#pragma unroll
                for (int c = 0; c < 64; ++c) vt[(64 * qc + c) * GT_STRIDE + t] = f2bf(x[c] * rstd);
            }
        }
        __syncthreads();
#pragma unroll
        for (int g = GLO; g < GHI; ++g) {
            f32x4 acc[4];
#pragma unroll
            for (int ct = 0; ct < 4; ++ct) acc[ct] = (f32x4){0.f, 0.f, 0.f, 0.f};
#pragma unroll
            for (int ks = 0; ks < 4; ++ks)
#pragma unroll
                for (int ct = 0; ct < 4; ++ct) {
                    const bf16x8 afrag = *(const LAS bf16x8*)(vt + (g * 64 + ct * 16 + r) * GT_STRIDE + 32 * ks + 8 * q4);
                    acc[ct] = __builtin_amdgcn_mfma_f32_16x16x32_bf16(afrag, bfrag[g][ks], acc[ct], 0, 0, 0);
                }
#pragma unroll
            for (int ct = 0; ct < 4; ++ct) {
                const int ch = g * 64 + ct * 16 + 4 * q4;
                const float u0 = __uint_as_float(uu[g][ct].x << 16), u1 = __uint_as_float(uu[g][ct].x & 0xffff0000u), u2 = __uint_as_float(uu[g][ct].y << 16), u3 = __uint_as_float(uu[g][ct].y & 0xffff0000u);
                uint2 w; w.x = pg8::cvt_pk_bf16(u0 * (acc[ct][0] + bsv[g]), u1 * (acc[ct][1] + bsv[g])); w.y = pg8::cvt_pk_bf16(u2 * (acc[ct][2] + bsv[g]), u3 * (acc[ct][3] + bsv[g]));
                *(uint2*)(MIX + (base + i) * D + SSMW + NAW + ch) = w;
            }
        }
    }
}
__device__ __forceinline__ void gate_phase(LAS unsigned char* lds, int l, int first, int stride) {
    const int tid = tid_opaque(), lane = tid & 63, wave = __builtin_amdgcn_readfirstlane(tid >> 6), r = lane & 15, q4 = lane >> 4;
    for (int it = first; it < MT / 128; it += stride) gate_item<0, 4>(lds, l, it, tid, wave, r, q4);
    __syncthreads();
}
__device__ __forceinline__ void gate_phase_split(LAS unsigned char* lds, int l, int rb, int nb) {
    const int tid = tid_opaque(), lane = tid & 63, wave = __builtin_amdgcn_readfirstlane(tid >> 6), r = lane & 15, q4 = lane >> 4;
    gate_item<0, 4>(lds, l, rb, tid, wave, r, q4);
    if (rb & 1) gate_item<2, 4>(lds, l, nb + (rb >> 1), tid, wave, r, q4); else gate_item<0, 2>(lds, l, nb + (rb >> 1), tid, wave, r, q4);
    __syncthreads();
}
constexpr int CH = 64, NCHUNK = MT / CH;
constexpr int BU_STRIDE = 132, SB_STRIDE = 136, YB_STRIDE = 264;
constexpr int SSM_WAVE_BYTES = 16 * BU_STRIDE * 4 + 16 * SB_STRIDE * 2, SSM_YB_OFF = NWAVES * SSM_WAVE_BYTES;
static_assert(SSM_WAVE_BYTES % 16 == 0 && SSM_YB_OFF + CH * YB_STRIDE * 2 <= LDS_CTL_OFF, "ssm lds map");
__device__ __forceinline__ float2 cmul(float2 a, float2 b) { return make_float2(a.x * b.x - a.y * b.y, a.x * b.y + a.y * b.x); }
__device__ __forceinline__ float2 cfma(float2 a, float2 b, float2 c) { return make_float2(fmaf(a.x, b.x, fmaf(-a.y, b.y, c.x)), fmaf(a.x, b.y, fmaf(a.y, b.x, c.y))); }
__device__ __forceinline__ void ssm_load_bm(bf16x8 (&bm)[8], const bf16x8* BMFg, int lane) {
#pragma unroll
    for (int tau = 0; tau < 8; ++tau) bm[tau] = BMFg[tau * 64 + lane];
}
__device__ __forceinline__ bf16x8 ssm_cvt_u(const f32x4 a, const f32x4 b, int q4) {
    const float u[8] = {a[0], a[1], a[2], a[3], b[0], b[1], b[2], b[3]};
    u32x4 w; unsigned ww[4];
#pragma unroll
    for (int i = 0; i < 4; ++i) {
        const unsigned hp = pg8::cvt_pk_bf16(u[2 * i], u[2 * i + 1]);
        const unsigned lp = pg8::cvt_pk_bf16(u[2 * i] - __uint_as_float(hp << 16), u[2 * i + 1] - __uint_as_float(hp & 0xffff0000u));
        ww[i] = (q4 & 2) ? lp : hp;
    }
    w.x = ww[0]; w.y = ww[1]; w.z = ww[2]; w.w = ww[3];
    return __builtin_bit_cast(bf16x8, w);
}
__device__ __forceinline__ bf16x8 ssm_load_u(const float* XS, size_t trow0, int g, int r, int q4) {
    const f32x4* src = (const f32x4*)(XS + (trow0 + r) * SSMW + g * SC + 8 * (q4 & 1));
    return ssm_cvt_u(src[0], src[1], q4);
}
__device__ __forceinline__ void ssm_bu_to_lds(LAS float* bul, const bf16x8 (&bm)[8], const bf16x8 uf, int r, int q4) {
#pragma unroll
    for (int tau = 0; tau < 8; ++tau) {
        const f32x4 d = __builtin_amdgcn_mfma_f32_16x16x32_bf16(bm[tau], uf, (f32x4){0.f, 0.f, 0.f, 0.f}, 0, 0, 0);
        *(LAS f32x4*)(bul + r * BU_STRIDE + 16 * tau + 4 * q4) = d;
    }
}
template <int DIR> __device__ __forceinline__ float2 ssm_dir_a(const bf16x8 (&uf)[4], LAS float* bul, const float2* LB, int l, int g, int lane, int r, int q4) {
    constexpr int d = DIR;
    const int pbase = ((l * 2 + d) * SG + g) * SP;
    const float2 lb = LB[pbase + lane];
    bf16x8 bm[8]; ssm_load_bm(bm, (const bf16x8*)(PWS + WS_BMF) + (size_t)((l * 2 + d) * SG + g) * 8 * 64, lane);
    float2 s = make_float2(0.f, 0.f);
    const LAS float* brd = bul + 2 * lane;
#pragma unroll
    for (int si = 0; si < 4; ++si) {
        ssm_bu_to_lds(bul, bm, uf[d ? 3 - si : si], r, q4);
#pragma unroll
        for (int step = 0; step < 16; ++step) { const f32x2 bv2 = *(const LAS f32x2*)(brd + (d ? 15 - step : step) * BU_STRIDE); s = cfma(lb, s, make_float2(bv2[0], bv2[1])); }
    }
    return s;
}
__device__ __forceinline__ void ssm_pass_a(LAS unsigned char* lds, int l, int vcu, int G) {
    const int tid = tid_opaque(), lane = tid & 63, wave = __builtin_amdgcn_readfirstlane(tid >> 6), r = lane & 15, q4 = lane >> 4;
    LAS float* bul = (LAS float*)(lds + wave * SSM_WAVE_BYTES);
    const float* XS = (const float*)(PWS + WS_XSSM);
    const float2* LB = (const float2*)(PWS + WS_SSMP);
    float2* E = (float2*)(PWS + WS_E);
    for (int it = vcu; it < 2 * NCHUNK; it += G) {
        const int ci = it >> 1, g = wave * 2 + (it & 1);
        bf16x8 uf[4];
        {
            f32x4 ur[4][2];
#pragma unroll
            for (int sub = 0; sub < 4; ++sub) { const f32x4* src = (const f32x4*)(XS + ((size_t)ci * CH + sub * 16 + r) * SSMW + g * SC + 8 * (q4 & 1)); ur[sub][0] = src[0]; ur[sub][1] = src[1]; }
#pragma unroll
            for (int sub = 0; sub < 4; ++sub) uf[sub] = ssm_cvt_u(ur[sub][0], ur[sub][1], q4);
        }
        float2 se[2];
        se[0] = ssm_dir_a<0>(uf, bul, LB, l, g, lane, r, q4);
        se[1] = ssm_dir_a<1>(uf, bul, LB, l, g, lane, r, q4);
#pragma unroll
        for (int d = 0; d < 2; ++d) E[((size_t)ci * 2 + d) * SG * SP + g * SP + lane] = se[d];
    }
}
__device__ __forceinline__ void ssm_carry(int l, int vcu, int G) {
    const int tid = tid_opaque(), lane = tid & 63, wave = __builtin_amdgcn_readfirstlane(tid >> 6);
    const float2* LB = (const float2*)(PWS + WS_SSMP);
    const float2* E = (const float2*)(PWS + WS_E); float2* SIN = (float2*)(PWS + WS_SIN);
    const float* st0 = PIN(5);
    for (int wi = wave * G + vcu; wi < (BATCH + DB) * 2 * SG; wi += G * NWAVES) {
        const bool lat = wi < DB * 2 * SG;
        const int w2 = lat ? wi : wi - DB * 2 * SG, g = w2 % SG, d = (w2 / SG) & 1, sq = w2 / (2 * SG);
        const int nC = lat ? DSEQ / CH : SEQ / CH, cbase = lat ? MC / CH + sq * (DSEQ / CH) : sq * (SEQ / CH);
        float2 lt = LB[((l * 2 + d) * SG + g) * SP + lane];
#pragma unroll
        for (int i = 0; i < 6; ++i) lt = cmul(lt, lt);
        float2 s = make_float2(0.f, 0.f);
        if (lat) { const float* st = st0 + (((((size_t)sq * DEPTH + l) * 2 + d) * SG + g) * SP + lane) * 2; s = make_float2(st[0], st[1]); }
        const size_t off = (size_t)d * SG * SP + g * SP + lane, cs = (size_t)2 * SG * SP;
        if (lat) {
#pragma unroll 1
            for (int k0 = 0; k0 < DSEQ / CH; k0 += 32) {
                float2 e[32];
#pragma unroll
                for (int k = 0; k < 32; ++k) e[k] = E[(size_t)(cbase + (d ? DSEQ / CH - 1 - (k0 + k) : k0 + k)) * cs + off];
#pragma unroll
                for (int k = 0; k < 32; ++k) { SIN[(size_t)(cbase + (d ? DSEQ / CH - 1 - (k0 + k) : k0 + k)) * cs + off] = s; s = cfma(lt, s, e[k]); }
            }
        } else {
            float2 e[SEQ / CH];
#pragma unroll
            for (int k = 0; k < SEQ / CH; ++k) e[k] = E[(size_t)(cbase + (d ? SEQ / CH - 1 - k : k)) * cs + off];
#pragma unroll
            for (int k = 0; k < SEQ / CH; ++k) { SIN[(size_t)(cbase + (d ? SEQ / CH - 1 - k : k)) * cs + off] = s; s = cfma(lt, s, e[k]); }
        }
    }
}
template <int DIR> __device__ __forceinline__ float2 ssm_dir_b(f32x4 (&yg)[4], const bf16x8 (&uf)[4], LAS float* bul, LAS bf16_t* sbw, const float2* LB, const float2* SIN,
                                                          int l, int g, int ci, int lane, int r, int q4) {
    constexpr int d = DIR;
    const int pbase = ((l * 2 + d) * SG + g) * SP;
    const float2 lb = LB[pbase + lane];
    float2 s = SIN[((size_t)ci * 2 + d) * SG * SP + g * SP + lane];
    bf16x8 bm[8]; ssm_load_bm(bm, (const bf16x8*)(PWS + WS_BMF) + (size_t)((l * 2 + d) * SG + g) * 8 * 64, lane);
    bf16x8 cf[4];
    { const bf16x8* cff = (const bf16x8*)(PWS + WS_CFF) + (size_t)((l * 2 + d) * SG + g) * 4 * 64 + lane;
#pragma unroll
      for (int ks = 0; ks < 4; ++ks) cf[ks] = cff[ks * 64]; }
    const LAS float* brd = bul + 2 * lane; LAS bf16_t* swr = sbw + 2 * lane; const LAS bf16_t* srd = sbw + r * SB_STRIDE + 8 * q4;
#pragma unroll
    for (int si = 0; si < 4; ++si) {
        constexpr int dummy = 0; (void)dummy;
        const int sub = d ? 3 - si : si;
        ssm_bu_to_lds(bul, bm, uf[sub], r, q4);
        f32x2 buv[16];
#pragma unroll
        for (int step = 0; step < 16; ++step) buv[step] = *(const LAS f32x2*)(brd + (d ? 15 - step : step) * BU_STRIDE);
#pragma unroll
        for (int step = 0; step < 16; ++step) { s = cfma(lb, s, make_float2(buv[step][0], buv[step][1]));
            *(LAS unsigned*)(swr + (d ? 15 - step : step) * SB_STRIDE) = pg8::cvt_pk_bf16(s.x, s.y); }
#pragma unroll
        for (int ks = 0; ks < 4; ++ks) {
            const bf16x8 sf = *(const LAS bf16x8*)(srd + 32 * ks);
            yg[sub] = __builtin_amdgcn_mfma_f32_16x16x32_bf16(cf[ks], sf, yg[sub], 0, 0, 0);
        }
    }
    return s;
}
__device__ __forceinline__ void ssm_group_b(f32x4 (&yg)[4], float2 (&sfin)[2], const bf16x8 (&uf)[4], const f32x4 (&us)[4], LAS float* bul, LAS bf16_t* sbw, LAS bf16_t* yb, const float2* LB, const float2* SIN,
                                            int l, int g, int ci, int lane, int r, int q4) {
#pragma unroll
    for (int s = 0; s < 4; ++s) yg[s] = (f32x4){0.f, 0.f, 0.f, 0.f};
    const f32x4 dv = *(const f32x4*)(PIN(22) + l * SSMW + g * SC + 4 * q4);
    sfin[0] = ssm_dir_b<0>(yg, uf, bul, sbw, LB, SIN, l, g, ci, lane, r, q4);
    sfin[1] = ssm_dir_b<1>(yg, uf, bul, sbw, LB, SIN, l, g, ci, lane, r, q4);
#pragma unroll
    for (int sub = 0; sub < 4; ++sub) {
        const int t = sub * 16 + r;
#pragma unroll
        for (int i = 0; i < 4; ++i) yg[sub][i] = pg8::gelu_fast(fmaf(dv[i], us[sub][i], yg[sub][i]));
        u32x2 w; w[0] = pg8::cvt_pk_bf16(yg[sub][0], yg[sub][1]); w[1] = pg8::cvt_pk_bf16(yg[sub][2], yg[sub][3]);
        *(LAS u32x2*)(yb + t * YB_STRIDE + g * SC + 4 * q4) = w;
    }
}
__device__ __forceinline__ void ssm_pass_b(LAS unsigned char* lds, int l, int vcu, int G) {
    const int tid = tid_opaque(), lane = tid & 63, wave = __builtin_amdgcn_readfirstlane(tid >> 6), r = lane & 15, q4 = lane >> 4;
    LAS float* bul = (LAS float*)(lds + wave * SSM_WAVE_BYTES);
    LAS bf16_t* sbw = (LAS bf16_t*)(lds + wave * SSM_WAVE_BYTES + 16 * BU_STRIDE * 4);
    LAS bf16_t* yb = (LAS bf16_t*)(lds + SSM_YB_OFF);
    const float* XS = (const float*)(PWS + WS_XSSM);
    const float2* LB = (const float2*)(PWS + WS_SSMP); const float2* BB = (const float2*)(PWS + WS_SSMP + 64 * 1024);
    const float2* SIN = (const float2*)(PWS + WS_SIN);
    const bf16_t* glt = (const bf16_t*)(PWS + WS_GLT) + (size_t)l * SSMW * SSMW;
    bf16_t* MIX = (bf16_t*)(PWS + WS_MIX);
    for (int ci = vcu; ci < NCHUNK; ci += G) {
        const bool lat = ci >= MC / CH;
        const int sq = lat ? (ci - MC / CH) / (DSEQ / CH) : ci / (SEQ / CH);
        const int nC = lat ? DSEQ / CH : SEQ / CH, cbase = lat ? MC / CH + sq * (DSEQ / CH) : sq * (SEQ / CH), k = ci - cbase;
        __syncthreads();
        bf16x8 uf[2][4]; f32x4 us[2][4];
        {
            f32x4 ur[2][4][2];
#pragma unroll
            for (int gi = 0; gi < 2; ++gi)
#pragma unroll
                for (int sub = 0; sub < 4; ++sub) { const f32x4* src = (const f32x4*)(XS + ((size_t)ci * CH + sub * 16 + r) * SSMW + (wave * 2 + gi) * SC + 8 * (q4 & 1)); ur[gi][sub][0] = src[0]; ur[gi][sub][1] = src[1]; }
#pragma unroll
            for (int gi = 0; gi < 2; ++gi)
#pragma unroll
                for (int sub = 0; sub < 4; ++sub) us[gi][sub] = *(const f32x4*)(XS + ((size_t)ci * CH + sub * 16 + r) * SSMW + (wave * 2 + gi) * SC + 4 * q4);
#pragma unroll
            for (int gi = 0; gi < 2; ++gi)
#pragma unroll
                for (int sub = 0; sub < 4; ++sub) uf[gi][sub] = ssm_cvt_u(ur[gi][sub][0], ur[gi][sub][1], q4);
        }
        f32x4 yg0[4], yg1[4]; float2 sf0[2], sf1[2];
        ssm_group_b(yg0, sf0, uf[0], us[0], bul, sbw, yb, LB, SIN, l, wave * 2 + 0, ci, lane, r, q4);
        ssm_group_b(yg1, sf1, uf[1], us[1], bul, sbw, yb, LB, SIN, l, wave * 2 + 1, ci, lane, r, q4);
        const float* gb = PIN(24) + l * SSMW;
        bf16x8 af[8][2];
#pragma unroll
        for (int ks = 0; ks < 8; ++ks)
#pragma unroll
            for (int a = 0; a < 2; ++a) af[ks][a] = ldg8(glt + (size_t)(wave * 32 + a * 16 + r) * SSMW + 32 * ks + 8 * q4);
        f32x4 gbv[2];
#pragma unroll
        for (int a = 0; a < 2; ++a) gbv[a] = *(const f32x4*)(gb + wave * 32 + a * 16 + 4 * q4);
        __syncthreads();
        f32x4 z[2][4];
#pragma unroll
        for (int a = 0; a < 2; ++a)
#pragma unroll
            for (int b = 0; b < 4; ++b) z[a][b] = (f32x4){0.f, 0.f, 0.f, 0.f};
#pragma unroll
        for (int ks = 0; ks < 8; ++ks) {
            bf16x8 bfv[4];
#pragma unroll
            for (int b = 0; b < 4; ++b) bfv[b] = *(const LAS bf16x8*)(yb + (b * 16 + r) * YB_STRIDE + 32 * ks + 8 * q4);
#pragma unroll
            for (int a = 0; a < 2; ++a)
#pragma unroll
                for (int b = 0; b < 4; ++b) z[a][b] = __builtin_amdgcn_mfma_f32_16x16x32_bf16(af[ks][a], bfv[b], z[a][b], 0, 0, 0);
        }
#pragma unroll
        for (int a = 0; a < 2; ++a) {
            const int n = wave * 32 + a * 16 + 4 * q4;
            const f32x4 bv = gbv[a];
#pragma unroll
            for (int b = 0; b < 4; ++b) {
                const f32x4 yv = a ? yg1[b] : yg0[b];
                float o[4];
#pragma unroll
                for (int i = 0; i < 4; ++i) o[i] = yv[i] * __builtin_amdgcn_rcpf(1.f + __builtin_amdgcn_exp2f(-1.4426950408889634f * (z[a][b][i] + bv[i])));
                uint2 w; w.x = pg8::cvt_pk_bf16(o[0], o[1]); w.y = pg8::cvt_pk_bf16(o[2], o[3]);
                *(uint2*)(MIX + ((size_t)ci * CH + b * 16 + r) * D + n) = w;
            }
        }
        if (!lat) {
#pragma unroll
            for (int gi = 0; gi < 2; ++gi)
#pragma unroll
                for (int d = 0; d < 2; ++d)
                    if (d ? k == 0 : k == nC - 1) { const float2 sv = gi ? sf1[d] : sf0[d];
                        float* o = POUT + O_ST + (((((size_t)sq * DEPTH + l) * 2 + d) * SG + wave * 2 + gi) * SP + lane) * 2; o[0] = sv.x; o[1] = sv.y; }
        }
    }
    __syncthreads();
}

#define XB_TMO      128
#define XB_XCNT(j)  (256  + 64 * (j))
#define XB_XSUB(j)  (1280 + 64 * (j))
#define XB_XGEN(j)  (2304 + 64 * (j))
#define XB_TOP      3328
#define XB_TOPGEN   3392
#define XCD_BAR_WORDS 3456
#define XB_SPIN_CAP (1u << 18)

__device__ __forceinline__ unsigned xb_ld(unsigned* p)              { return __hip_atomic_load(p, __ATOMIC_RELAXED, __HIP_MEMORY_SCOPE_AGENT); }
__device__ __forceinline__ unsigned xb_add(unsigned* p, unsigned v) { return __hip_atomic_fetch_add(p, v, __ATOMIC_RELAXED, __HIP_MEMORY_SCOPE_AGENT); }
__device__ __forceinline__ unsigned xb_xcc_id() { return (unsigned)__builtin_amdgcn_s_getreg((3 << 11) | 20) & 0xFu; }
#define XB_SPIN(cond, bar) do { unsigned _sp = 0; while (cond) { __builtin_amdgcn_s_sleep(1); \
    if ((++_sp & 255u) == 0u) { if (xb_ld(&(bar)[XB_TMO])) break; if (_sp > XB_SPIN_CAP) { atomicAdd(&(bar)[XB_TMO], 1u); break; } } } } while (0)

struct XcdBarrier {
    unsigned* bar; unsigned x;
    volatile LAS unsigned* st;
};

__device__ __forceinline__ XcdBarrier xcd_barrier_post(unsigned* bar, volatile LAS unsigned* st) {
    XcdBarrier b; b.bar = bar; b.x = xb_xcc_id(); b.st = st;
    if (threadIdx.x == 0) (void)xb_add(&bar[XB_XCNT(b.x)], 1u);
    return b;
}
__device__ __forceinline__ void xcd_barrier_complete(unsigned* bar, unsigned x, unsigned& nloc, unsigned& nx) {
    const unsigned G = gridDim.x * gridDim.y * gridDim.z;
    unsigned sum, cnt, mine, sp = 0u;
    for (;;) {
        sum = 0u; cnt = 0u; mine = 0u;
#pragma unroll
        for (unsigned j = 0; j < 16; ++j) { const unsigned c = xb_ld(&bar[XB_XCNT(j)]); sum += c; cnt += (c > 0u) ? 1u : 0u; mine = (j == x) ? c : mine; }
        if (sum == G) break;
        __builtin_amdgcn_s_sleep(1);
        if ((++sp & 255u) == 0u) { if (xb_ld(&bar[XB_TMO])) break; if (sp > XB_SPIN_CAP) { atomicAdd(&bar[XB_TMO], 1u); break; } }
    }
    nloc = mine > 0u ? mine : 1u; nx = cnt > 0u ? cnt : 1u;
}

__device__ __forceinline__ void xcd_barrier(const XcdBarrier& b) {
    asm volatile("s_waitcnt vmcnt(0)" ::: "memory");
    __syncthreads();
    if (threadIdx.x == 0) {
        unsigned* bar = b.bar;
        __builtin_amdgcn_s_waitcnt(0);
        unsigned nloc = b.st[0], nx = b.st[1];
        if (nloc == 0u) { xcd_barrier_complete(bar, b.x, nloc, nx); b.st[0] = nloc; b.st[1] = nx; }
        const unsigned old = xb_add(&bar[XB_XSUB(b.x)], 1u);
        const unsigned gen = old / nloc;
        if (old + 1u == (gen + 1u) * nloc) {
            __builtin_amdgcn_fence(__ATOMIC_RELEASE, "agent");
            asm volatile("s_waitcnt vmcnt(0)" ::: "memory");
            const unsigned og = xb_add(&bar[XB_TOP], 1u);
            const unsigned tg = og / nx;
            if (og + 1u == (tg + 1u) * nx) xb_add(&bar[XB_TOPGEN], 1u);
            else XB_SPIN(xb_ld(&bar[XB_TOPGEN]) == tg, bar);
            __builtin_amdgcn_fence(__ATOMIC_ACQUIRE, "agent");
            xb_add(&bar[XB_XGEN(b.x)], 1u);
            asm volatile("s_waitcnt vmcnt(0)" ::: "memory");
        } else {
            XB_SPIN(xb_ld(&bar[XB_XGEN(b.x)]) == gen, bar);
            __builtin_amdgcn_fence(__ATOMIC_ACQUIRE, "agent");
            asm volatile("s_waitcnt vmcnt(0)" ::: "memory");
        }
    }
    __syncthreads();
}

__device__ __forceinline__ void passa_arrive(LAS unsigned char* lds, int l) {
    asm volatile("s_waitcnt vmcnt(0)" ::: "memory");
    __syncthreads();
    if (threadIdx.x == 0) {
        unsigned* ctl = (unsigned*)(PWS + WS_CTL); volatile LAS unsigned* st = (volatile LAS unsigned*)(lds + LDS_CTL_OFF);
        const unsigned nloc = st[0], x = xb_xcc_id();
        const unsigned old = xb_add(&ctl[CW_PASSA + 64 * (16 * l + (int)x)], 1u);
        if (old + 1u == nloc) { __builtin_amdgcn_fence(__ATOMIC_RELEASE, "agent"); asm volatile("s_waitcnt vmcnt(0)" ::: "memory"); xb_add(&ctl[CW_PASSA_TOP + 64 * l], 1u); }
    }
}
__device__ __forceinline__ void passa_wait(LAS unsigned char* lds, int l) {
    if (threadIdx.x == 0) {
        unsigned* ctl = (unsigned*)(PWS + WS_CTL); volatile LAS unsigned* st = (volatile LAS unsigned*)(lds + LDS_CTL_OFF);
        const unsigned nx = st[1];
        XB_SPIN(xb_ld(&ctl[CW_PASSA_TOP + 64 * l]) < nx, ctl + CW_BAR);
        __builtin_amdgcn_fence(__ATOMIC_ACQUIRE, "agent"); asm volatile("s_waitcnt vmcnt(0)" ::: "memory");
    }
    __syncthreads();
}

#define PHASE_FN __device__ __forceinline__
PHASE_FN void ph_prologue(LAS unsigned char* lds, int vcu, int G) { prologue_phase(lds, vcu, G); }
PHASE_FN void ph_x0(int vcu, int G) { x0_phase(vcu, G); }
PHASE_FN void ph_ffn_in(LAS unsigned char* lds, int l, int second, int G, int bx) {
    unsigned char* wl = PWS + WS_W + (size_t)l * WL_STRIDE;
    pg8::Gemm g{(const bf16_t*)(PWS + WS_H), (const bf16_t*)(wl + (second ? WO_W1B : WO_W1A)), MT, 2 * FF, D};
    pg8::StaticOrder S; S.init(MT, 2 * FF, G, bx);
    pg8::EpiFfnIn E{l, second};
    pg8::gemm_phase<pg8::EpiFfnIn, pg8::StaticOrder, true, true>(lds, g, S, E);
}
PHASE_FN void ph_res(LAS unsigned char* lds, int l, int kind, int G, int bx) {
    unsigned char* wl = PWS + WS_W + (size_t)l * WL_STRIDE;
    const bool wo = kind == 1;
    pg8::Gemm g{(const bf16_t*)(PWS + (wo ? WS_MIX : WS_ACT)), (const bf16_t*)(wl + (kind == 0 ? WO_W2A : wo ? WO_WOUT : WO_W2B)), MT, D, wo ? D : FF};
    pg8::StaticOrder S; S.init(MT, D, G, bx);
    pg8::EpiRes E{l, kind};
    pg8::gemm_phase<pg8::EpiRes, pg8::StaticOrder, true, true>(lds, g, S, E);
}
PHASE_FN void ph_win(LAS unsigned char* lds, int l, int G, int bx) {
    unsigned char* wl = PWS + WS_W + (size_t)l * WL_STRIDE;
    pg8::Gemm g{(const bf16_t*)(PWS + WS_H), (const bf16_t*)(wl + WO_WIN), MT, INC, D};
    pg8::StaticOrder S; S.init(MT, INC, G, bx);
    pg8::EpiWin E{l};
    pg8::gemm_phase<pg8::EpiWin, pg8::StaticOrder, true, true>(lds, g, S, E);
}
PHASE_FN void ph_mix1(LAS unsigned char* lds, int l, int vcu, int G, int sub) {
    for (int i = 0; i <= ((sub >> 0) & 1); ++i) ssm_pass_a(lds, l, vcu, G);
    passa_arrive(lds, l);
    for (int i = 0; i <= ((sub >> 1) & 1); ++i) attn_ctx_phase(lds, vcu, G);
    for (int i = 0; i <= ((sub >> 2) & 1); ++i) attn_na_phase(lds, l, vcu, G);
    (void)sub;
    passa_wait(lds, l); ssm_carry(l, vcu, G);
}
PHASE_FN void ph_mix2(LAS unsigned char* lds, int l, int vcu, int G) {
    if (G >= 2 && NCHUNK > G && NCHUNK <= 2 * G) {
        const int h0 = NCHUNK - G, nb = G - h0;
        if (2 * (MT / 128 - nb) == nb) { if (vcu >= h0) gate_phase_split(lds, l, vcu - h0, nb); }
        else gate_phase(lds, l, vcu >= h0 ? vcu - h0 : MT, nb);
    }
    else gate_phase(lds, l, vcu, G);
    ssm_pass_b(lds, l, vcu, G);
}

__global__ void __launch_bounds__(NWAVES * 64, 2) mega(Params p) {
    extern __shared__ __attribute__((aligned(16))) unsigned char lds_raw[];
    LAS unsigned char* lds = (LAS unsigned char*)lds_raw;
    const int G = gridDim.x, bx = blockIdx.x;
    const int vcu = (G % 8 == 0) ? (bx % 8) * (G / 8) + bx / 8 : bx;
    {
        volatile LAS unsigned* st0 = (volatile LAS unsigned*)(lds + LDS_CTL_OFF);
        if (threadIdx.x < 16) st0[threadIdx.x] = 0u;
        __syncthreads();
        (void)xcd_barrier_post((unsigned*)(PWS + WS_CTL) + CW_BAR, st0);
    }
    for (int ph = p.ph_lo, rep = 0; ph < p.ph_hi;) {
        int Gp = G, vp = vcu, bp = bx; asm volatile("" : "+s"(Gp), "+s"(vp), "+s"(bp));
        if (ph == PH_PRO) { ph_prologue(lds, vp, Gp); }
        else if (ph == PH_X0) { ph_x0(vp, Gp); }
        else {
            const int l = (ph - 2) / PH_PER_LAYER, q = (ph - 2) % PH_PER_LAYER + 2;
            if (q == PH_F1IN) ph_ffn_in(lds, l, 0, Gp, bp);
            else if (q == PH_F2IN) ph_ffn_in(lds, l, 1, Gp, bp);
            else if (q == PH_F1OUT) ph_res(lds, l, 0, Gp, bp);
            else if (q == PH_WOUT) ph_res(lds, l, 1, Gp, bp);
            else if (q == PH_F2OUT) ph_res(lds, l, 2, Gp, bp);
            else if (q == PH_WIN) ph_win(lds, l, Gp, bp);
            else if (q == PH_MIX1) ph_mix1(lds, l, vp, Gp, p.rep_mask >> 16);
            else if (q == PH_MIX2) ph_mix2(lds, l, vp, Gp);
        }
        const int kind = ph < 2 ? ph : (ph - 2) % PH_PER_LAYER + 2;
        const bool again = rep == 0 && ((p.rep_mask >> kind) & 1);
        if (again || ph + 1 < p.ph_hi) {
            if (ph == PH_PRO) cooperative_groups::this_grid().sync();
            else { XcdBarrier bar; bar.bar = (unsigned*)(PWS + WS_CTL) + CW_BAR; bar.x = xb_xcc_id(); bar.st = (volatile LAS unsigned*)(lds + LDS_CTL_OFF); xcd_barrier(bar); }
        }
        if (again) rep = 1; else { rep = 0; ++ph; }
    }
}
}

extern "C" void kernel_launch(void* const* d_in, const int* in_sizes, int n_in, void* d_out, int out_size, void* d_ws, size_t ws_size, hipStream_t stream) {
    static int grid = 0;
    if (grid == 0) {
        if (n_in != 33 || ws_size < WS_END) { fprintf(stderr, "kernel_launch: unexpected n_in %d / ws_size %zu\n", n_in, ws_size); grid = -1; return; }
        int dev = 0, cus = 0;
        if (hipGetDevice(&dev) != hipSuccess || hipDeviceGetAttribute(&cus, hipDeviceAttributeMultiprocessorCount, dev) != hipSuccess) { grid = -1; return; }
        if (hipFuncSetAttribute((const void*)mega, hipFuncAttributeMaxDynamicSharedMemorySize, LDS_BYTES) != hipSuccess) { fprintf(stderr, "hipFuncSetAttribute failed\n"); grid = -1; return; }
        grid = cus;
    }
    if (grid < 0) return;
    Params p{};
    for (int i = 0; i < 33; ++i) p.in[i] = (const float*)d_in[i];
    p.out = (float*)d_out; p.ws = (unsigned char*)d_ws;
    p.ph_lo = 0; p.ph_hi = NPHASES; p.rep_mask = PROBE_REP_MASK;
    if (hipMemsetAsync((char*)d_ws + WS_CTL, 0, WS_MOD + (size_t)DEPTH * 5 * NMOD * D * 4, stream) != hipSuccess) { fprintf(stderr, "memset of control words failed\n"); return; }
    void* args[] = {&p};
    const hipError_t e = hipLaunchCooperativeKernel((const void*)mega, dim3(grid), dim3(NWAVES * 64), args, LDS_BYTES, stream);
    if (e != hipSuccess) fprintf(stderr, "cooperative launch failed: %s (grid %d)\n", hipGetErrorString(e), grid);
}
```

Measured before the change: 2.569 ms.

## Replace grid-wide phase barriers with per-XCD row-split semaphores across mega-kernel phases

Most of the grid-wide barriers between the persistent kernel's phases (prologue, FFN in/out, input projection, mixing, output projection) are replaced with slot-based arrive/wait semaphores. When the grid is 256 CUs, each XCD is assigned a fixed set of 256-row M tiles through new StaticOrder modes, so consumer phases only wait for the producer rows they need, and GEMM epilogues raise or wait on semaphores at chosen tile indices. The mix1/mix2 and prologue/x0 phases are merged, NA attention prefetches K and context KV into registers, and the weight column permutations are rearranged to match the epilogue column mapping. The synchronisation protocol becomes much more intricate and the fast path only applies for one specific grid and shape configuration, which raises the risk of races or deadlock.

```diff
diff --git a/kernel.hip b/kernel.hip
--- a/kernel.hip
+++ b/kernel.hip
@@ -51,13 +51,15 @@
 #define PIN(i) ((const float*)(const GASP float*)karg64<8 * (i)>())
 #define POUT ((float*)(GASP float*)karg64<8 * 33>())
 #define PWS ((unsigned char*)(GASP unsigned char*)karg64<8 * 34>())
-constexpr int NWAVES = 8, LDS_BYTES = 147456, LDS_CTL_OFF = LDS_BYTES - 64, CW_BAR = 4096, CW_PASSA = 1024, CW_PASSA_TOP = 3200;
+constexpr int NWAVES = 8, LDS_BYTES = 147456, LDS_CTL_OFF = LDS_BYTES - 64, CW_BAR = 4096, CW_SP = 8192, CW_SP_TOP = 65536;
 constexpr size_t WL_STRIDE = 40 * MiB, WO_W1A = 0, WO_W2A = 11 * MiB, WO_WIN = 16 * MiB + MiB / 2, WO_WOUT = 21 * MiB, WO_W1B = 23 * MiB, WO_W2B = 34 * MiB;
 enum { PH_PRO = 0, PH_X0 = 1, PH_F1IN = 2, PH_F1OUT, PH_WIN, PH_MIX1, PH_MIX2, PH_WOUT, PH_F2IN, PH_F2OUT, PH_PER_LAYER = 8 };
 constexpr int NPHASES = 2 + DEPTH * PH_PER_LAYER;
 constexpr int PROBE_REP_MASK = 0;
 
 
+__device__ __forceinline__ void sp_arrive(__attribute__((address_space(3))) unsigned char* lds, int slot);
+__device__ __forceinline__ void sp_wait(__attribute__((address_space(3))) unsigned char* lds, int slot);
 namespace pg8 {
 #define PG8_LAS __attribute__((address_space(3)))
 typedef unsigned short bf16_t;
@@ -71,19 +73,34 @@
 __host__ __device__ __forceinline__ int perm32(int rho) { const int n = rho >> 4, i = rho & 15; return 8 * (i >> 2) + 4 * n + (i & 3); }
 
 struct Unit { int pm, pn, mask; };
-struct Gemm { const bf16_t* A; const bf16_t* Bt; int M, N, K; };
+struct Gemm { const bf16_t* A; const bf16_t* Bt; int M, N, K, hooks; };
 
 struct StaticOrder {
-    int nM, nN, nwg, G, c;
-    __host__ __device__ void init(int M, int N, int G_, int c_) { nM = M / BM; nN = N / BM; nwg = nM * nN; G = G_; c = c_; }
+    int nM, nN, nwg, G, c, mode;
+    __host__ __device__ void init(int M, int N, int G_, int c_, int mode_ = 0) { nM = M / BM; nN = N / BM; nwg = nM * nN; G = G_; c = c_; mode = mode_; }
     __host__ __device__ bool next(int i, Unit& u) const {
-        const int rfull = nwg / G, left = nwg - rfull * G;
-        long L = (long)i * G + c; u.mask = 3;
-        if (i == rfull && left > 0 && 2 * left <= G) { if (c >= 2 * left) return false; L = (long)i * G + (c >> 1); u.mask = 1 << (c & 1); }
-        if (L >= nwg) return false;
-        int wgid = (int)L; { const int q = nwg / NXCD, r = nwg % NXCD, xcd = wgid % NXCD, off = wgid / NXCD; wgid = (xcd < r ? xcd * (q + 1) : r * (q + 1) + (xcd - r) * q) + off; }
-        const int nig = WGM * nN, gid = wgid / nig, fm = gid * WGM, gsz = (nM - fm) < WGM ? (nM - fm) : WGM;
-        u.pm = fm + ((wgid % nig) % gsz); u.pn = (wgid % nig) / gsz; return true;
+        int pm = 0, pn = 0, mask = 3; bool ok = true;
+        if (mode == 1) {
+            const int x = c & 7, j = c >> 3, t = j >> 1;
+            if (i == 0) { pm = 12 * x + (j & 7); pn = j >> 3; }
+            else if (i == 1) { pm = 12 * x + 8 + (t & 3); pn = t >> 2; mask = 1 << (j & 1); }
+            else ok = false;
+        } else if (mode >= 2) {
+            const int x = c & 7, j = c >> 3, per = 12 * nN, rf = per / 32, lf = per - rf * 32, jt = mode == 3 ? j - 16 : j;
+            int w = 32 * i + j;
+            if (i >= rf) { if (i == rf && lf > 0 && 2 * lf <= (mode == 3 ? 16 : 32) && jt >= 0 && jt < 2 * lf) { w = 32 * rf + (jt >> 1); mask = 1 << (jt & 1); } else { ok = false; w = 0; } }
+            const int w2 = w - 8 * nN;
+            pm = w < 8 * nN ? 12 * x + (w & 7) : 12 * x + 8 + (w2 & 3); pn = w < 8 * nN ? w >> 3 : w2 >> 2;
+        } else {
+            const int rfull = nwg / G, left = nwg - rfull * G;
+            long L = (long)i * G + c;
+            if (i == rfull && left > 0 && 2 * left <= G) { if (c >= 2 * left) ok = false; L = (long)i * G + (c >> 1); mask = 1 << (c & 1); }
+            if (L >= nwg) { ok = false; L = 0; }
+            int wgid = (int)L; { const int q = nwg / NXCD, r = nwg % NXCD, xcd = wgid % NXCD, off = wgid / NXCD; wgid = (xcd < r ? xcd * (q + 1) : r * (q + 1) + (xcd - r) * q) + off; }
+            const int nig = WGM * nN, gid = wgid / nig, fm = gid * WGM, gsz = (nM - fm) < WGM ? (nM - fm) : WGM;
+            pm = fm + ((wgid % nig) % gsz); pn = (wgid % nig) / gsz;
+        }
+        u.pm = pm; u.pn = pn; u.mask = mask; return ok;
     }
     __device__ __forceinline__ void a_ready(const Unit&) const {}
     __device__ __forceinline__ void done(const Unit&) const {}
@@ -145,7 +162,7 @@
         f32x4 ga[2], gb[2], wa[2], wb[2];
 #pragma unroll
         for (int bj = 0; bj < 2; ++bj) {
-            const int col = u.pn * 256 + bj * 128 + wc * 32 + 8 * fq;
+            const int col = u.pn * 256 + wc * 64 + bj * 32 + 8 * fq;
             ga[bj] = *(const f32x4*)(gate + col) * fac; gb[bj] = *(const f32x4*)(gate + col + 4) * fac;
             wa[bj] = (f32x4){0.f, 0.f, 0.f, 0.f}; wb[bj] = wa[bj];
             if (wn) { wa[bj] = *(const f32x4*)(wnp + col); wb[bj] = *(const f32x4*)(wnp + col + 4); }
@@ -158,7 +175,7 @@
                 float ssq = 0.f;
 #pragma unroll
                 for (int bj = 0; bj < 2; ++bj) {
-                    const size_t ro = (size_t)row * D + u.pn * 256 + bj * 128 + wc * 32 + 8 * fq;
+                    const size_t ro = (size_t)row * D + u.pn * 256 + wc * 64 + bj * 32 + 8 * fq;
                     f32x4 x0, x1;
                     { const f32x8 fv = __builtin_convertvector(*(const GASP f16x8*)((const GASP _Float16*)rp + ro), f32x8); x0 = fv.lo; x1 = fv.hi; }
                     x0 += ga[bj] * acc[ai][bj][m][0]; x1 += gb[bj] * acc[ai][bj][m][1];
@@ -268,7 +285,7 @@
                         const f32x4 v0 = acc[ai][bj][m][0], v1 = acc[ai][bj][m][1];
                         u32x4 w; w.x = cvt_pk_bf16(gelu_fast(v0[0]), gelu_fast(v0[1])); w.y = cvt_pk_bf16(gelu_fast(v0[2]), gelu_fast(v0[3]));
                         w.z = cvt_pk_bf16(gelu_fast(v1[0]), gelu_fast(v1[1])); w.w = cvt_pk_bf16(gelu_fast(v1[2]), gelu_fast(v1[3]));
-                        *(u32x4*)(O + (size_t)(row0 + ai * 128 + m * 16) * GMW + bj * 128 + wc * 32 + 8 * fq) = w;
+                        *(u32x4*)(O + (size_t)(row0 + ai * 128 + m * 16) * GMW + wc * 64 + bj * 32 + 8 * fq) = w;
                     }
         }
     }
@@ -364,7 +381,8 @@
             }
         }
         if constexpr (ALIGN_EPI) { if (wr == 0) PG8_BAR; }
-        if constexpr (!Epi::AFTER_DRAIN) { E(acc, cur, wr, wc, fr, fq); S.done(cur); }
+        if ((g.hooks >> 31) && ui == ((g.hooks >> 24) & 127)) sp_wait(lds, ((g.hooks >> 16) & 255) - 1);
+        if constexpr (!Epi::AFTER_DRAIN) { E(acc, cur, wr, wc, fr, fq); S.done(cur); if (g.hooks) { if ((g.hooks & 255) && ui == ((g.hooks >> 8) & 255)) sp_arrive(lds, (g.hooks & 255) - 1); if (!(g.hooks >> 31) && ((g.hooks >> 16) & 255) && ui == ((g.hooks >> 24) & 255)) sp_wait(lds, ((g.hooks >> 16) & 255) - 1); } }
         if (!has_next) break;
 #pragma unroll
         for (int a = 0; a < 2; ++a)
@@ -412,7 +430,7 @@
         *(pg8::u32x4*)(WT + (size_t)(nd0 + n) * K + k0 + 8 * c) = o; }
     asm volatile("s_waitcnt lgkmcnt(0)" ::: "memory");
 }
-__device__ __forceinline__ void prologue_phase(LAS unsigned char* lds, int vcu, int G) {
+__device__ __forceinline__ void prologue_adaln(LAS unsigned char* lds, int vcu, int G) {
     const int tid = tid_opaque(), lane = tid & 63, wave = __builtin_amdgcn_readfirstlane(tid >> 6);
     {
         LAS float* sc = (LAS float*)lds;
@@ -456,6 +474,9 @@
         }
         __syncthreads();
     }
+}
+__device__ __forceinline__ void prologue_rest(LAS unsigned char* lds, int vcu, int G) {
+    const int tid = tid_opaque(), lane = tid & 63, wave = __builtin_amdgcn_readfirstlane(tid >> 6);
     {
         LAS float* scr = (LAS float*)(lds + wave * 16384);
         const int gw = vcu * NWAVES + wave, NGW = G * NWAVES;
@@ -472,17 +493,17 @@
                 transpose_item(W, D, 2 * FF, WT, kb * 64, bj * FF + 128 * pn + x, nd0, scr, lane);
             } else if (which == 1 || which == 5) {
                 const float* W = (which == 1 ? PIN(11) : PIN(32)) + (size_t)l * FF * D; bf16_t* WT = (bf16_t*)(wl + (which == 1 ? WO_W2A : WO_W2B));
-                const int nblk = D / 32, kb = r / nblk, nd0 = (r % nblk) * 32;
-                transpose_item(W, FF, D, WT, kb * 64, nd0, nd0, scr, lane);
+                const int nblk = D / 32, kb = r / nblk, nd0 = (r % nblk) * 32; const int c = nd0 % 256, bj = c / 128, wc = (c % 128) / 32;
+                transpose_item(W, FF, D, WT, kb * 64, (nd0 - c) + 64 * wc + 32 * bj, nd0, scr, lane);
             } else if (which == 2) {
                 const float* W = PIN(13) + (size_t)l * D * INC; bf16_t* WT = (bf16_t*)(wl + WO_WIN);
                 const int nblk = INC / 32, kb = r / nblk, nd0 = (r % nblk) * 32; const int pn = nd0 / 256, c = nd0 % 256;
-                int ns0 = nd0; if (pn >= 1 && pn <= 4) { const int bj = c / 128, wc = (c % 128) / 32; ns0 = 256 * pn + 64 * wc + 32 * bj; }
+                int ns0 = nd0; if ((pn >= 1 && pn <= 4) || pn >= 7) { const int bj = c / 128, wc = (c % 128) / 32; ns0 = 256 * pn + 64 * wc + 32 * bj; }
                 transpose_item(W, D, INC, WT, kb * 64, ns0, nd0, scr, lane);
             } else {
                 const float* W = PIN(14) + (size_t)l * D * D; bf16_t* WT = (bf16_t*)(wl + WO_WOUT);
-                const int nblk = D / 32, kb = r / nblk, nd0 = (r % nblk) * 32;
-                transpose_item(W, D, D, WT, kb * 64, nd0, nd0, scr, lane);
+                const int nblk = D / 32, kb = r / nblk, nd0 = (r % nblk) * 32; const int c = nd0 % 256, bj = c / 128, wc = (c % 128) / 32;
+                transpose_item(W, D, D, WT, kb * 64, (nd0 - c) + 64 * wc + 32 * bj, nd0, scr, lane);
             }
         }
     }
@@ -501,7 +522,7 @@
 #pragma unroll
             for (int j = 0; j < 8; ++j) { kv[j] = cki[sl + j * NSLOT]; vv[j] = cvi[sl + j * NSLOT]; }
             wsb[sl] = f2bf(w0); glt[sl] = f2bf(g0);
-            rs[sl] = 0.f; if (sl + NSLOT < DEPTH * 3 * MT) rs[sl + NSLOT] = 0.f;
+            if (sl >= MT) rs[sl] = 0.f; if (sl + NSLOT < DEPTH * 3 * MT) rs[sl + NSLOT] = 0.f;
 #pragma unroll
             for (int j = 0; j < 8; ++j) { const int idx = sl + j * NSLOT;
                 const int d = idx % HD, h = (idx / HD) % NH, t = (idx / (HD * NH)) % PAST, l = (idx / (HD * NH * PAST)) % DEPTH, b = idx / (HD * NH * PAST * DEPTH);
@@ -543,13 +564,16 @@
         }
     }
 }
-__device__ __forceinline__ void x0_phase(int vcu, int G) {
+__device__ __forceinline__ void x0_ab(LAS unsigned char* lds, int vcu, int G, int es) {
     const int tid = tid_opaque(), lane = tid & 63, wave = __builtin_amdgcn_readfirstlane(tid >> 6);
     const int gw = vcu * NWAVES + wave, NGW = G * NWAVES;
     const float* modb = (const float*)(PWS + WS_MOD);
     {
         const float* gain = PIN(9); const float* xp = PIN(0); const float* xs = PIN(1); bf16_t* Hb = (bf16_t*)(PWS + WS_H); float* rs = (float*)(PWS + WS_ROWSS);
-        for (int row = gw; row < MT; row += NGW) {
+        for (int ri = 0, row_lin = gw; row_lin < MT; ++ri, row_lin += NGW) {
+            int row = row_lin;
+            if (es >= 0) { if (ri < 8) { const int k = gw + ri * NGW; row = 12 * (k >> 11) * 256 + (k & 2047); } else { const int k = gw + (ri - 8) * NGW; row = (12 * (k >> 10) + 8) * 256 + (k & 1023); }
+                if (ri == 8) sp_arrive(lds, es); }
             const float* src = row < MC ? xp + (size_t)row * D : xs + (size_t)(row - MC) * D;
             const float* sc = modb + (size_t)modrow(row) * NMOD * D + 1 * D;
             float4 v[4]; float ss = 0.f;
@@ -579,6 +603,11 @@
             wn[idx] = g * (1.f + modb[((size_t)l * 5 + mr) * NMOD * D + (3 * j + 1) * D + c]);
         }
     }
+}
+__device__ __forceinline__ void x0_c(int vcu, int G) {
+    const int tid = tid_opaque(), lane = tid & 63, wave = __builtin_amdgcn_readfirstlane(tid >> 6);
+    const int gw = vcu * NWAVES + wave, NGW = G * NWAVES;
+    const float* modb = (const float*)(PWS + WS_MOD);
     {
         float* shw = (float*)(PWS + WS_SHW);
         constexpr int TPL = (2 * 2 * FF + INC) / 16;
@@ -746,23 +775,38 @@
 }
 constexpr int NAV_STRIDE = 520, NA_WV_OFF = 512 * AK_STRIDE * 2, NA_WB_OFF = NA_WV_OFF + 64 * NAV_STRIDE * 2;
 static_assert(NA_WB_OFF + 15 * 32 * 4 <= LDS_CTL_OFF && ATT_V_OFF + 64 * AV_STRIDE * 2 <= NA_WB_OFF, "NA lds map");
-__device__ __forceinline__ void na_stage_window(LAS unsigned char* lds, const bf16_t* kg, const bf16_t* vg, int row0, int nrows, int tid) {
-    LAS bf16_t* kl = (LAS bf16_t*)lds; LAS bf16_t* vl = (LAS bf16_t*)(lds + NA_WV_OFF);
+struct NaK { bf16x8 k[8]; };
+__device__ __forceinline__ void na_k_load(NaK& w, const bf16_t* kg, int row0, int nrows, int tid) {
     const int ntok = nrows * 64;
-    {
-        bf16x8 kr[8];
-#pragma unroll
-        for (int i = 0; i < 8; ++i) { const int c = tid + NWAVES * 64 * i, part = c & 7; int tok = c >> 3; tok = tok < ntok ? tok : ntok - 1; kr[i] = ldg8(kg + (size_t)(row0 * GW + tok) * NAW + part * 8); }
-#pragma unroll
-        for (int i = 0; i < 8; ++i) { const int c = tid + NWAVES * 64 * i, tok = c >> 3, part = c & 7; if (tok < ntok) *(LAS bf16x8*)(kl + tok * AK_STRIDE + part * 8) = kr[i]; }
-    }
-    {
-        bf16x8 vr[8];
-#pragma unroll
-        for (int i = 0; i < 8; ++i) { const int c = tid + NWAVES * 64 * i, d = c >> 6; int part = c & 63; part = part * 8 < ntok ? part : (ntok >> 3) - 1; vr[i] = ldg8(vg + (size_t)d * DSEQ + row0 * GW + part * 8); }
-#pragma unroll
-        for (int i = 0; i < 8; ++i) { const int c = tid + NWAVES * 64 * i, d = c >> 6, part = c & 63; if (part * 8 < ntok) *(LAS bf16x8*)(vl + d * NAV_STRIDE + part * 8) = vr[i]; }
-    }
+#pragma unroll
+    for (int i = 0; i < 8; ++i) { const int c = tid + NWAVES * 64 * i, part = c & 7; int tok = c >> 3; tok = tok < ntok ? tok : ntok - 1; w.k[i] = ldg8(kg + (size_t)(row0 * GW + tok) * NAW + part * 8); }
+}
+__device__ __forceinline__ void na_k_store(LAS unsigned char* lds, const NaK& w, int nrows, int tid) {
+    LAS bf16_t* kl = (LAS bf16_t*)lds; const int ntok = nrows * 64;
+#pragma unroll
+    for (int i = 0; i < 8; ++i) { const int c = tid + NWAVES * 64 * i, tok = c >> 3, part = c & 7; if (tok < ntok) *(LAS bf16x8*)(kl + tok * AK_STRIDE + part * 8) = w.k[i]; }
+}
+__device__ __forceinline__ void na_stage_v(LAS unsigned char* lds, const bf16_t* vg, int row0, int nrows, int tid) {
+    LAS bf16_t* vl = (LAS bf16_t*)(lds + NA_WV_OFF); const int ntok = nrows * 64;
+    bf16x8 vr[8];
+#pragma unroll
+    for (int i = 0; i < 8; ++i) { const int c = tid + NWAVES * 64 * i, d = c >> 6; int part = c & 63; part = part * 8 < ntok ? part : (ntok >> 3) - 1; vr[i] = ldg8(vg + (size_t)d * DSEQ + row0 * GW + part * 8); }
+#pragma unroll
+    for (int i = 0; i < 8; ++i) { const int c = tid + NWAVES * 64 * i, d = c >> 6, part = c & 63; if (part * 8 < ntok) *(LAS bf16x8*)(vl + d * NAV_STRIDE + part * 8) = vr[i]; }
+}
+struct NaC { bf16x8 k[4], v[4]; };
+__device__ __forceinline__ void na_c_load(NaC& w, const bf16_t* ksrc, const bf16_t* vsrc, int tid) {
+#pragma unroll
+    for (int i = 0; i < 4; ++i) { const int c = tid + NWAVES * 64 * i, row = c >> 3, part = c & 7; w.k[i] = ldg8(ksrc + (size_t)row * HD + part * 8); }
+#pragma unroll
+    for (int i = 0; i < 4; ++i) { const int c = tid + NWAVES * 64 * i, d = c >> 5, part = c & 31; w.v[i] = ldg8(vsrc + (size_t)d * 256 + part * 8); }
+}
+__device__ __forceinline__ void na_c_store(LAS unsigned char* lds, const NaC& w, int tid) {
+    LAS bf16_t* kl = (LAS bf16_t*)lds; LAS bf16_t* vl = (LAS bf16_t*)(lds + ATT_V_OFF);
+#pragma unroll
+    for (int i = 0; i < 4; ++i) { const int c = tid + NWAVES * 64 * i, row = c >> 3, part = c & 7; *(LAS bf16x8*)(kl + row * AK_STRIDE + part * 8) = w.k[i]; }
+#pragma unroll
+    for (int i = 0; i < 4; ++i) { const int c = tid + NWAVES * 64 * i, d = c >> 5, part = c & 31; *(LAS bf16x8*)(vl + d * AV_STRIDE + part * 8) = w.v[i]; }
 }
 __device__ __forceinline__ void attn_na_phase(LAS unsigned char* lds, int l, int vcu, int G) {
     const int tid = tid_opaque(), lane = tid & 63, wave = __builtin_amdgcn_readfirstlane(tid >> 6), r = lane & 15, q4 = lane >> 4;
@@ -779,6 +823,9 @@
 #pragma unroll
     for (int i = 0; i < 8; ++i) { const int kcol = kc0 + 8 * q4 + i; const bool valid = kcol >= cs && kcol < cs + 16;
         int dc = kcol - qcol + 15; dc = dc < 0 ? 0 : (dc > 30 ? 30 : dc); bidx[i] = valid ? dc : 31; }
+    NaC ck;
+    if (vcu < DB * NH * (GW / IR)) { const int h0 = (vcu / (GW / IR)) % NH, b0 = vcu / ((GW / IR) * NH);
+        na_c_load(ck, (const bf16_t*)(PWS + WS_CK) + (((size_t)l * DB + b0) * NH + h0) * PAST * HD, (const bf16_t*)(PWS + WS_CVT) + (((size_t)l * DB + b0) * NH + h0) * HD * PAST, tid); }
     for (int it = vcu; it < DB * NH * (GW / IR); it += G) {
         const int rg = it % (GW / IR), h = (it / (GW / IR)) % NH, b = it / ((GW / IR) * NH);
         const int R0 = rg * IR;
@@ -790,8 +837,9 @@
         bf16x8 qa[NT][2];
 #pragma unroll
         for (int t = 0; t < NT; ++t) { qa[t][0] = ldg8(qbase + (size_t)t * 2 * GW * NAW); qa[t][1] = ldg8(qbase + (size_t)t * 2 * GW * NAW + 32); }
+        NaK wk; na_k_load(wk, kg, lo, 8, tid);
         __syncthreads();
-        attn_stage_kv(lds, (const bf16_t*)(PWS + WS_CK) + (((size_t)l * DB + b) * NH + h) * PAST * HD, HD, (const bf16_t*)(PWS + WS_CVT) + (((size_t)l * DB + b) * NH + h) * HD * PAST, tid);
+        na_c_store(lds, ck, tid);
         if (tid < 15 * 32) { const int dr = tid >> 5, dc = tid & 31; ((LAS float*)(lds + NA_WB_OFF))[tid] = dc < 31 ? rpb_l[(size_t)h * 15 * 31 + dr * 31 + dc] * 1.4426950408889634f : -1e30f; }
         __syncthreads();
         f32x4 o[NT][4]; float m[NT], ls[NT];
@@ -808,21 +856,24 @@
             __builtin_amdgcn_sched_barrier(0);
         }
         const LAS float* btab = (const LAS float*)(lds + NA_WB_OFF);
-#pragma unroll 1
+#pragma unroll
         for (int pass = 0; pass < 2; ++pass) {
             const int base = lo + 8 * pass, nrows = pass == 0 ? 8 : hi - (lo + 8) + 1;
             __syncthreads();
-            na_stage_window(lds, kg, vg, base, nrows, tid);
+            na_k_store(lds, wk, nrows, tid); na_stage_v(lds, vg, base, nrows, tid);
             __syncthreads();
+            if (pass == 0) na_k_load(wk, kg, lo + 8, hi - (lo + 8) + 1, tid);
+            else { const int itn = it + G < DB * NH * (GW / IR) ? it + G : it, hn = (itn / (GW / IR)) % NH, bn = itn / ((GW / IR) * NH);
+                na_c_load(ck, (const bf16_t*)(PWS + WS_CK) + (((size_t)l * DB + bn) * NH + hn) * PAST * HD, (const bf16_t*)(PWS + WS_CVT) + (((size_t)l * DB + bn) * NH + hn) * HD * PAST, tid); }
 #pragma unroll
             for (int t = 0; t < NT; ++t) {
                 const int row = R0 + rl0 + 2 * t;
                 bf16x8 qf[2]; qf[0] = qa[t][0]; qf[1] = qa[t][1];
                 int rs = row - 4; rs = rs < 0 ? 0 : (rs > GW - 8 ? GW - 8 : rs);
-#pragma unroll 1
-                for (int sl = 0; sl < nrows; ++sl) {
+                const int sl0 = rs > base ? rs - base : 0, sl1 = rs + 8 - base < nrows ? rs + 8 - base : nrows;
+#pragma unroll 2
+                for (int sl = sl0; sl < sl1; ++sl) {
                     const int wr = base + sl;
-                    if (wr < rs || wr >= rs + 8) continue;
                     const LAS bf16_t* ka = (const LAS bf16_t*)lds + (sl * GW + kc0 + koff) * AK_STRIDE + 8 * q4;
                     const LAS bf16_t* vl = (const LAS bf16_t*)(lds + NA_WV_OFF) + r * NAV_STRIDE + sl * GW + kc0 + 8 * q4;
                     const bf16x8 a0 = *(const LAS bf16x8*)ka, a1 = *(const LAS bf16x8*)(ka + 32), b0 = *(const LAS bf16x8*)(ka + 4 * AK_STRIDE), b1 = *(const LAS bf16x8*)(ka + 4 * AK_STRIDE + 32);
@@ -973,14 +1024,22 @@
     }
     return s;
 }
-__device__ __forceinline__ void ssm_pass_a(LAS unsigned char* lds, int l, int vcu, int G) {
+__device__ __forceinline__ void ssm_pass_a(LAS unsigned char* lds, int l, int vcu, int G, bool wsp) {
     const int tid = tid_opaque(), lane = tid & 63, wave = __builtin_amdgcn_readfirstlane(tid >> 6), r = lane & 15, q4 = lane >> 4;
     LAS float* bul = (LAS float*)(lds + wave * SSM_WAVE_BYTES);
     const float* XS = (const float*)(PWS + WS_XSSM);
     const float2* LB = (const float2*)(PWS + WS_SSMP);
     float2* E = (float2*)(PWS + WS_E);
-    for (int it = vcu; it < 2 * NCHUNK; it += G) {
-        const int ci = it >> 1, g = wave * 2 + (it & 1);
+    int first = vcu, step = G, cnt = (2 * NCHUNK - vcu + G - 1) / G;
+    if (wsp) { const int bxx = blockIdx.x, x = bxx & 7, q = bxx >> 3; const bool head = q >= 24, two = x < 4;
+        step = 1;
+        if (!head && two) { cnt = 2; first = (x * 24 + q) * 2; }
+        else if (!head) { cnt = 3; first = 192 + ((x - 4) * 24 + q) * 3; }
+        else if (two) { cnt = 4; first = 480 + (x * 8 + (q - 24)) * 4; }
+        else { cnt = 5; first = 608 + ((x - 4) * 8 + (q - 24)) * 5; } }
+    for (int k = 0; k < cnt; ++k) {
+        const int it = first + k * step; if (it >= 2 * NCHUNK) break;
+        const int ci = it >> 1, g = (it & 1) * 8 + wave;
         bf16x8 uf[4];
         {
             f32x4 ur[4][2];
@@ -1076,7 +1135,7 @@
         *(LAS u32x2*)(yb + t * YB_STRIDE + g * SC + 4 * q4) = w;
     }
 }
-__device__ __forceinline__ void ssm_pass_b(LAS unsigned char* lds, int l, int vcu, int G) {
+__device__ __forceinline__ void ssm_pass_b(LAS unsigned char* lds, int l, int vcu, int G, int rs_slot) {
     const int tid = tid_opaque(), lane = tid & 63, wave = __builtin_amdgcn_readfirstlane(tid >> 6), r = lane & 15, q4 = lane >> 4;
     LAS float* bul = (LAS float*)(lds + wave * SSM_WAVE_BYTES);
     LAS bf16_t* sbw = (LAS bf16_t*)(lds + wave * SSM_WAVE_BYTES + 16 * BU_STRIDE * 4);
@@ -1086,7 +1145,11 @@
     const float2* SIN = (const float2*)(PWS + WS_SIN);
     const bf16_t* glt = (const bf16_t*)(PWS + WS_GLT) + (size_t)l * SSMW * SSMW;
     bf16_t* MIX = (bf16_t*)(PWS + WS_MIX);
-    for (int ci = vcu; ci < NCHUNK; ci += G) {
+    const int nit = rs_slot >= 0 ? (vcu < NCHUNK - G ? 2 : 1) : (NCHUNK - vcu + G - 1) / G;
+    for (int ii = 0; ii < nit; ++ii) {
+        int ci = vcu + ii * G;
+        if (rs_slot >= 0) ci = ii == 0 ? 4 * (12 * (vcu >> 5) + ((vcu & 31) >> 2)) + (vcu & 3) : 4 * (12 * (vcu >> 4) + 8 + ((vcu & 15) >> 2)) + (vcu & 3);
+        if (rs_slot >= 0 && ii == 1) sp_arrive(lds, rs_slot);
         const bool lat = ci >= MC / CH;
         const int sq = lat ? (ci - MC / CH) / (DSEQ / CH) : ci / (SEQ / CH);
         const int nC = lat ? DSEQ / CH : SEQ / CH, cbase = lat ? MC / CH + sq * (DSEQ / CH) : sq * (SEQ / CH), k = ci - cbase;
@@ -1158,6 +1221,7 @@
                         float* o = POUT + O_ST + (((((size_t)sq * DEPTH + l) * 2 + d) * SG + wave * 2 + gi) * SP + lane) * 2; o[0] = sv.x; o[1] = sv.y; }
         }
     }
+    if (rs_slot >= 0 && nit < 2) sp_arrive(lds, rs_slot);
     __syncthreads();
 }
 
@@ -1229,67 +1293,116 @@
     __syncthreads();
 }
 
-__device__ __forceinline__ void passa_arrive(LAS unsigned char* lds, int l) {
+__device__ __forceinline__ void sp_arrive(LAS unsigned char* lds, int slot) {
     asm volatile("s_waitcnt vmcnt(0)" ::: "memory");
     __syncthreads();
     if (threadIdx.x == 0) {
         unsigned* ctl = (unsigned*)(PWS + WS_CTL); volatile LAS unsigned* st = (volatile LAS unsigned*)(lds + LDS_CTL_OFF);
-        const unsigned nloc = st[0], x = xb_xcc_id();
-        const unsigned old = xb_add(&ctl[CW_PASSA + 64 * (16 * l + (int)x)], 1u);
-        if (old + 1u == nloc) { __builtin_amdgcn_fence(__ATOMIC_RELEASE, "agent"); asm volatile("s_waitcnt vmcnt(0)" ::: "memory"); xb_add(&ctl[CW_PASSA_TOP + 64 * l], 1u); }
-    }
-}
-__device__ __forceinline__ void passa_wait(LAS unsigned char* lds, int l) {
+        __builtin_amdgcn_s_waitcnt(0);
+        const unsigned x = xb_xcc_id();
+        unsigned nloc = st[0];
+        if (nloc == 0u) { unsigned nx; xcd_barrier_complete(ctl + CW_BAR, x, nloc, nx); st[0] = nloc; st[1] = nx; }
+        const unsigned old = xb_add(&ctl[CW_SP + 64 * (16 * slot + (int)x)], 1u);
+        if (old + 1u == nloc) { __builtin_amdgcn_fence(__ATOMIC_RELEASE, "agent"); asm volatile("s_waitcnt vmcnt(0)" ::: "memory"); xb_add(&ctl[CW_SP_TOP + 64 * slot], 1u); }
+    }
+}
+__device__ __forceinline__ void sp_wait(LAS unsigned char* lds, int slot) {
     if (threadIdx.x == 0) {
         unsigned* ctl = (unsigned*)(PWS + WS_CTL); volatile LAS unsigned* st = (volatile LAS unsigned*)(lds + LDS_CTL_OFF);
         const unsigned nx = st[1];
-        XB_SPIN(xb_ld(&ctl[CW_PASSA_TOP + 64 * l]) < nx, ctl + CW_BAR);
+        XB_SPIN(xb_ld(&ctl[CW_SP_TOP + 64 * slot]) < nx, ctl + CW_BAR);
         __builtin_amdgcn_fence(__ATOMIC_ACQUIRE, "agent"); asm volatile("s_waitcnt vmcnt(0)" ::: "memory");
     }
     __syncthreads();
 }
 
+__device__ __forceinline__ void sp_arrive_wait(LAS unsigned char* lds, int a, int w) {
+    asm volatile("s_waitcnt vmcnt(0)" ::: "memory");
+    __syncthreads();
+    if (threadIdx.x == 0) {
+        unsigned* ctl = (unsigned*)(PWS + WS_CTL); volatile LAS unsigned* st = (volatile LAS unsigned*)(lds + LDS_CTL_OFF);
+        __builtin_amdgcn_s_waitcnt(0);
+        const unsigned x = xb_xcc_id();
+        unsigned nloc = st[0], nx = st[1];
+        if (nloc == 0u) { xcd_barrier_complete(ctl + CW_BAR, x, nloc, nx); st[0] = nloc; st[1] = nx; }
+        const unsigned old = xb_add(&ctl[CW_SP + 64 * (16 * a + (int)x)], 1u);
+        const unsigned seen = xb_ld(&ctl[CW_SP_TOP + 64 * w]);
+        if (old + 1u == nloc) { __builtin_amdgcn_fence(__ATOMIC_RELEASE, "agent"); asm volatile("s_waitcnt vmcnt(0)" ::: "memory"); xb_add(&ctl[CW_SP_TOP + 64 * a], 1u); }
+        if (seen < nx) XB_SPIN(xb_ld(&ctl[CW_SP_TOP + 64 * w]) < nx, ctl + CW_BAR);
+        __builtin_amdgcn_fence(__ATOMIC_ACQUIRE, "agent"); asm volatile("s_waitcnt vmcnt(0)" ::: "memory");
+    }
+    __syncthreads();
+}
+__device__ __forceinline__ bool chain_on(int G);
+
 #define PHASE_FN __device__ __forceinline__
-PHASE_FN void ph_prologue(LAS unsigned char* lds, int vcu, int G) { prologue_phase(lds, vcu, G); }
-PHASE_FN void ph_x0(int vcu, int G) { x0_phase(vcu, G); }
+__device__ __forceinline__ bool win_split_on(int G) { return G == 256 && (MT / 256) * (INC / 256) / 256 == 3; }
+__device__ __forceinline__ bool rowsplit_on(int G) { return G == 256 && MT / 256 == 96 && D / 256 == 4; }
+__device__ __forceinline__ bool chain_on(int G) { return rowsplit_on(G) && win_split_on(G) && NCHUNK - G == G / 2 && MT == 12 * G * NWAVES; }
+PHASE_FN void ph_prologue(LAS unsigned char* lds, int vcu, int G) {
+    prologue_adaln(lds, vcu, G); sp_arrive(lds, 2);
+    prologue_rest(lds, vcu, G);  sp_arrive_wait(lds, 3, 2);
+    const bool rs = rowsplit_on(G) && MT == 12 * G * NWAVES;
+    x0_ab(lds, vcu, G, rs ? 32 : -1);
+    sp_wait(lds, 3); x0_c(vcu, G);
+    if (chain_on(G)) sp_arrive_wait(lds, 33, 32); else if (rs) sp_arrive(lds, 33);
+}
 PHASE_FN void ph_ffn_in(LAS unsigned char* lds, int l, int second, int G, int bx) {
     unsigned char* wl = PWS + WS_W + (size_t)l * WL_STRIDE;
-    pg8::Gemm g{(const bf16_t*)(PWS + WS_H), (const bf16_t*)(wl + (second ? WO_W1B : WO_W1A)), MT, 2 * FF, D};
-    pg8::StaticOrder S; S.init(MT, 2 * FF, G, bx);
+    const bool rs = rowsplit_on(G), rsw = rs && (second || l > 0), rs0 = rs && !second && l == 0 && MT == 12 * G * NWAVES;
+    const int eslot = rs0 ? 32 : second ? 10 + l : 14, wslot = rs0 ? 33 : second ? 12 + l : 15;
+    if ((rsw || rs0) && !chain_on(G)) sp_wait(lds, eslot);
+    const int pes = (second ? 20 : 16) + l, pas = (second ? 22 : 18) + l;
+    pg8::Gemm g{(const bf16_t*)(PWS + WS_H), (const bf16_t*)(wl + (second ? WO_W1B : WO_W1A)), MT, 2 * FF, D, (rs ? (pes + 1) | (5 << 8) : 0) | (rsw ? ((wslot + 1) << 16) | (1 << 24) : 0) | (rs0 ? (int)(((unsigned)(wslot + 1) << 16) | 0x80000000u) : 0)};
+    pg8::StaticOrder S; S.init(MT, 2 * FF, G, bx, rs ? ((!second && l > 0) ? 3 : 2) : 0);
     pg8::EpiFfnIn E{l, second};
     pg8::gemm_phase<pg8::EpiFfnIn, pg8::StaticOrder, true, true>(lds, g, S, E);
+    if (chain_on(G)) sp_arrive_wait(lds, pas, pes); else if (rs) sp_arrive(lds, pas);
 }
 PHASE_FN void ph_res(LAS unsigned char* lds, int l, int kind, int G, int bx) {
     unsigned char* wl = PWS + WS_W + (size_t)l * WL_STRIDE;
     const bool wo = kind == 1;
-    pg8::Gemm g{(const bf16_t*)(PWS + (wo ? WS_MIX : WS_ACT)), (const bf16_t*)(wl + (kind == 0 ? WO_W2A : wo ? WO_WOUT : WO_W2B)), MT, D, wo ? D : FF};
-    pg8::StaticOrder S; S.init(MT, D, G, bx);
+    const bool rs = rowsplit_on(G), rsp = rs && (kind != 2 || l + 1 < DEPTH);
+    const int eslot = kind == 0 ? 24 + l : kind == 1 ? 10 + l : 14, aslot = kind == 0 ? 26 + l : kind == 1 ? 12 + l : 15;
+    const bool rsc = rs && (kind != 1 || (win_split_on(G) && NCHUNK - G == G / 2));
+    const int ces = (kind == 0 ? 16 : kind == 1 ? 28 : 20) + l, cas = (kind == 0 ? 18 : kind == 1 ? 30 : 22) + l;
+    if (rsc && !chain_on(G)) sp_wait(lds, ces);
+    pg8::Gemm g{(const bf16_t*)(PWS + (wo ? WS_MIX : WS_ACT)), (const bf16_t*)(wl + (kind == 0 ? WO_W2A : wo ? WO_WOUT : WO_W2B)), MT, D, wo ? D : FF, (rsp ? eslot + 1 : 0) | (rsc ? (cas + 1) << 16 : 0)};
+    pg8::StaticOrder S; S.init(MT, D, G, bx, (rsp || rsc) ? 1 : 0);
     pg8::EpiRes E{l, kind};
     pg8::gemm_phase<pg8::EpiRes, pg8::StaticOrder, true, true>(lds, g, S, E);
+    if (rsp && chain_on(G)) sp_arrive_wait(lds, aslot, eslot); else if (rsp) sp_arrive(lds, aslot);
 }
 PHASE_FN void ph_win(LAS unsigned char* lds, int l, int G, int bx) {
     unsigned char* wl = PWS + WS_W + (size_t)l * WL_STRIDE;
-    pg8::Gemm g{(const bf16_t*)(PWS + WS_H), (const bf16_t*)(wl + WO_WIN), MT, INC, D};
-    pg8::StaticOrder S; S.init(MT, INC, G, bx);
+    const bool sp = win_split_on(G), rs = sp && rowsplit_on(G);
+    if (rs && !chain_on(G)) sp_wait(lds, 24 + l);
+    pg8::Gemm g{(const bf16_t*)(PWS + WS_H), (const bf16_t*)(wl + WO_WIN), MT, INC, D, (sp ? (6 + l + 1) | (((MT / 256) * (INC / 256) / 256 - 1) << 8) : 0) | (rs ? (int)(((unsigned)(26 + l + 1) << 16) | 0x80000000u) : 0)};
+    pg8::StaticOrder S; S.init(MT, INC, G, bx, rs ? 2 : 0);
     pg8::EpiWin E{l};
     pg8::gemm_phase<pg8::EpiWin, pg8::StaticOrder, true, true>(lds, g, S, E);
-}
-PHASE_FN void ph_mix1(LAS unsigned char* lds, int l, int vcu, int G, int sub) {
-    for (int i = 0; i <= ((sub >> 0) & 1); ++i) ssm_pass_a(lds, l, vcu, G);
-    passa_arrive(lds, l);
+    if (chain_on(G)) sp_arrive_wait(lds, 8 + l, 6 + l); else if (sp) sp_arrive(lds, 8 + l);
+}
+PHASE_FN void ph_mix(LAS unsigned char* lds, int l, int vcu, int G, int sub) {
+    const bool wsp = win_split_on(G);
+    if (wsp && !chain_on(G)) sp_wait(lds, 6 + l);
+    for (int i = 0; i <= ((sub >> 0) & 1); ++i) ssm_pass_a(lds, l, vcu, G, wsp);
+    if (wsp) sp_arrive_wait(lds, l, 8 + l); else sp_arrive(lds, l);
     for (int i = 0; i <= ((sub >> 1) & 1); ++i) attn_ctx_phase(lds, vcu, G);
+    sp_wait(lds, l); ssm_carry(l, vcu, G);
+    sp_arrive(lds, 4 + l);
     for (int i = 0; i <= ((sub >> 2) & 1); ++i) attn_na_phase(lds, l, vcu, G);
     (void)sub;
-    passa_wait(lds, l); ssm_carry(l, vcu, G);
-}
-PHASE_FN void ph_mix2(LAS unsigned char* lds, int l, int vcu, int G) {
+    sp_wait(lds, 4 + l);
     if (G >= 2 && NCHUNK > G && NCHUNK <= 2 * G) {
         const int h0 = NCHUNK - G, nb = G - h0;
         if (2 * (MT / 128 - nb) == nb) { if (vcu >= h0) gate_phase_split(lds, l, vcu - h0, nb); }
         else gate_phase(lds, l, vcu >= h0 ? vcu - h0 : MT, nb);
     }
     else gate_phase(lds, l, vcu, G);
-    ssm_pass_b(lds, l, vcu, G);
+    const bool mrs = wsp && rowsplit_on(G) && NCHUNK - G == G / 2;
+    ssm_pass_b(lds, l, vcu, G, mrs ? 28 + l : -1);
+    if (mrs && chain_on(G)) sp_arrive_wait(lds, 30 + l, 28 + l); else if (mrs) sp_arrive(lds, 30 + l);
 }
 
 __global__ void __launch_bounds__(NWAVES * 64, 2) mega(Params p) {
@@ -1305,8 +1418,8 @@
     }
     for (int ph = p.ph_lo, rep = 0; ph < p.ph_hi;) {
         int Gp = G, vp = vcu, bp = bx; asm volatile("" : "+s"(Gp), "+s"(vp), "+s"(bp));
+        if (ph == PH_X0 || (ph >= 2 && (ph - 2) % PH_PER_LAYER + 2 == PH_MIX2)) { ++ph; continue; }
         if (ph == PH_PRO) { ph_prologue(lds, vp, Gp); }
-        else if (ph == PH_X0) { ph_x0(vp, Gp); }
         else {
             const int l = (ph - 2) / PH_PER_LAYER, q = (ph - 2) % PH_PER_LAYER + 2;
             if (q == PH_F1IN) ph_ffn_in(lds, l, 0, Gp, bp);
@@ -1315,14 +1428,14 @@
             else if (q == PH_WOUT) ph_res(lds, l, 1, Gp, bp);
             else if (q == PH_F2OUT) ph_res(lds, l, 2, Gp, bp);
             else if (q == PH_WIN) ph_win(lds, l, Gp, bp);
-            else if (q == PH_MIX1) ph_mix1(lds, l, vp, Gp, p.rep_mask >> 16);
-            else if (q == PH_MIX2) ph_mix2(lds, l, vp, Gp);
+            else if (q == PH_MIX1) ph_mix(lds, l, vp, Gp, p.rep_mask >> 16);
         }
         const int kind = ph < 2 ? ph : (ph - 2) % PH_PER_LAYER + 2;
         const bool again = rep == 0 && ((p.rep_mask >> kind) & 1);
-        if (again || ph + 1 < p.ph_hi) {
-            if (ph == PH_PRO) cooperative_groups::this_grid().sync();
-            else { XcdBarrier bar; bar.bar = (unsigned*)(PWS + WS_CTL) + CW_BAR; bar.x = xb_xcc_id(); bar.st = (volatile LAS unsigned*)(lds + LDS_CTL_OFF); xcd_barrier(bar); }
+        const int lyr = ph < 2 ? 0 : (ph - 2) / PH_PER_LAYER;
+        if ((again || ph + 1 < p.ph_hi) && !(kind == PH_WIN && win_split_on(Gp)) && !(rowsplit_on(Gp) && ((kind == PH_PRO && MT == 12 * Gp * NWAVES) || kind == PH_WOUT || kind == PH_F1IN || kind == PH_F2IN || kind == PH_F1OUT || (kind == PH_MIX1 && win_split_on(Gp) && NCHUNK - Gp == Gp / 2) || (kind == PH_F2OUT && lyr + 1 < DEPTH)))) {
+            if (p.ph_lo < 0) cooperative_groups::this_grid().sync();
+            { XcdBarrier bar; bar.bar = (unsigned*)(PWS + WS_CTL) + CW_BAR; bar.x = xb_xcc_id(); bar.st = (volatile LAS unsigned*)(lds + LDS_CTL_OFF); xcd_barrier(bar); }
         }
         if (again) rep = 1; else { rep = 0; ++ph; }
     }
```

Measured after the change: 2.390 ms. -7.0%, faster.
